# Optimization experiments

Hardware: AMD Instinct MI355X
Metric: run time of the kernel (lower is better)

## Reference

```python
"""Two layers of a hybrid diffusion / flow-matching backbone over latent tokens with an un-noised context prefix.

Each layer (same weights for context and latent tokens):
  adaLN-modulated half-step SwiGLU FFN (macaron 1)
  adaLN-modulated parallel token mixing: one combined input projection feeding
    A) bidirectional chunkwise mLSTM (2-D axial rotary on latent q/k, context scan state carried into latent scans)
    B) 2-D neighbourhood attention (8x16 clamped window, learned 2-D relative bias) plus all context keys in one softmax
    C) bidirectional RG-LRU after a centred width-4 depthwise conv (context scan state carried into latent scans)
    each branch projected to D_MODEL, merged by per-channel sigmoid gates from the input, one output projection
  adaLN-modulated half-step SwiGLU FFN (macaron 2)
then a final RMSNorm on the latent stream.

Inputs: x (BATCH, SEQ, D_MODEL), c (BATCH, D_MODEL), ctx (BATCH, CTX_LEN, D_MODEL), c_ctx (D_MODEL,),
per-layer parameters stacked on a leading DEPTH axis. Output: (BATCH, SEQ, D_MODEL).
"""
import jax, jax.numpy as jnp
from jax import lax

D_MODEL = 2048
BATCH = 4
SEQ = 2048
DEPTH = 2

GRID_W = 64
CTX_LEN = 256
EPS = 1e-6
D_FF = (11 * D_MODEL) // 4
N_MOD = 9
BRANCH_W = D_MODEL // 2
N_BRANCH = 3
M_HEADS = 4
M_HEAD_DIM = BRANCH_W // M_HEADS
M_CHUNK = 64
ROPE_BASE = 10000.0
NA_HEADS = 8
NA_HEAD_DIM = BRANCH_W // NA_HEADS
NA_KH = 8
NA_KW = 16
LRU_BLOCKS = 8
LRU_BLOCK_DIM = BRANCH_W // LRU_BLOCKS
LRU_CONV = 4
LRU_C = 8.0
IN_SPLITS = (BRANCH_W, BRANCH_W, BRANCH_W, BRANCH_W, 4 * M_HEADS, BRANCH_W, BRANCH_W, BRANCH_W, BRANCH_W, BRANCH_W, N_BRANCH * D_MODEL)
P_IN = sum(IN_SPLITS)


def rmsnorm(x, g):
    xf = x.astype(jnp.float32)
    y = xf * lax.rsqrt(jnp.mean(xf * xf, axis=-1, keepdims=True) + EPS)
    return (y * g.astype(jnp.float32)).astype(x.dtype)


def adaln(x, g, shift, scale):
    return rmsnorm(x, g) * (1 + scale) + shift


def swiglu(h, w_in, w_out):
    gte, up = jnp.split(h @ w_in, 2, axis=-1)
    return (jax.nn.silu(gte) * up) @ w_out


def split_cols(p):
    idx, acc = [], 0
    for s in IN_SPLITS[:-1]:
        acc += s
        idx.append(acc)
    return jnp.split(p, idx, axis=-1)


def rope_2d(t, prow, pcol):
    half = t.shape[-1] // 2

    def rot(u, pos):
        nf = u.shape[-1] // 2
        inv = ROPE_BASE ** (-jnp.arange(nf, dtype=jnp.float32) / nf)
        ang = pos.astype(jnp.float32)[:, None] * inv[None, :]
        cos = jnp.cos(ang)[None, :, None, :]
        sin = jnp.sin(ang)[None, :, None, :]
        u1, u2 = u[..., :nf], u[..., nf:]
        return jnp.concatenate([u1 * cos - u2 * sin, u1 * sin + u2 * cos], axis=-1)

    return jnp.concatenate([rot(t[..., :half], prow), rot(t[..., half:], pcol)], axis=-1)


def _to_chunks(t):
    b, l, h = t.shape[:3]
    t = t.reshape((b, l // M_CHUNK, M_CHUNK, h) + t.shape[3:])
    return jnp.swapaxes(jnp.moveaxis(t, 1, 0), 2, 3)


def mlstm_scan(q, k, v, i_pre, f_pre, state, need_out):
    """Chunkwise mLSTM with exponential input gate, sigmoid forget gate and max stabiliser.
    q,k,v: (B, L, H, dh) f32; i_pre, f_pre: (B, L, H) f32; state = (C (B,H,dh,dh), n (B,H,dh), m (B,H))."""
    b, l, h, dh = q.shape
    tril = jnp.tril(jnp.ones((M_CHUNK, M_CHUNK), dtype=bool))

    def step(carry, inp):
        c_mem, n_mem, m_prev = carry
        qc, kc, vc, ic, lf = inp
        cum = jnp.cumsum(lf, axis=-1)
        logw = jnp.where(tril, cum[..., :, None] - cum[..., None, :] + ic[..., None, :], -jnp.inf)
        m_row = jnp.maximum(cum + m_prev[..., None], jnp.max(logw, axis=-1))
        m_new = m_row[..., -1]
        w_state = jnp.exp(cum[..., -1:] - cum + ic - m_new[..., None])
        decay = jnp.exp(cum[..., -1] + m_prev - m_new)
        c_new = decay[..., None, None] * c_mem + jnp.einsum('bhs,bhsv,bhsk->bhvk', w_state, vc, kc)
        n_new = decay[..., None] * n_mem + jnp.einsum('bhs,bhsk->bhk', w_state, kc)
        if not need_out:
            return (c_new, n_new, m_new), None
        inter = jnp.exp(cum + m_prev[..., None] - m_row)
        sc = jnp.einsum('bhtk,bhsk->bhts', qc, kc) * jnp.exp(logw - m_row[..., None])
        num = inter[..., None] * jnp.einsum('bhvk,bhtk->bhtv', c_mem, qc) + jnp.einsum('bhts,bhsv->bhtv', sc, vc)
        den = inter * jnp.einsum('bhk,bhtk->bht', n_mem, qc) + jnp.sum(sc, axis=-1)
        hid = num / jnp.maximum(jnp.abs(den), jnp.exp(-m_row))[..., None]
        return (c_new, n_new, m_new), hid

    xs = (_to_chunks(q), _to_chunks(k), _to_chunks(v), _to_chunks(i_pre), _to_chunks(jax.nn.log_sigmoid(f_pre)))
    state, hs = lax.scan(step, state, xs)
    if need_out:
        hs = jnp.transpose(hs, (1, 0, 3, 2, 4)).reshape(b, l, h, dh)
    return hs, state


def _flip(t):
    return jnp.flip(t, axis=1)


def mlstm_branch(q, k, v, o, g, qc, kc, vc, oc, gc, b_i, b_f, gn, prow, pcol, need_ctx_out):
    f32 = jnp.float32
    b, l = q.shape[:2]
    lc = qc.shape[1]
    heads = lambda t: t.reshape(t.shape[0], t.shape[1], M_HEADS, M_HEAD_DIM).astype(f32)
    kscale = M_HEAD_DIM ** -0.5
    q = rope_2d(heads(q), prow, pcol)
    k = rope_2d(heads(k), prow, pcol) * kscale
    v = heads(v)
    qc, kc, vc = heads(qc), heads(kc) * kscale, heads(vc)
    g = g.astype(f32).reshape(b, l, 2, 2, M_HEADS)
    gc = gc.astype(f32).reshape(b, lc, 2, 2, M_HEADS)
    zero = (jnp.zeros((b, M_HEADS, M_HEAD_DIM, M_HEAD_DIM), f32), jnp.zeros((b, M_HEADS, M_HEAD_DIM), f32),
            jnp.full((b, M_HEADS), -jnp.inf, f32))
    outs, outs_c = [], []
    for d in range(2):
        fl = _flip if d == 1 else (lambda t: t)
        hc_d, st = mlstm_scan(fl(qc), fl(kc), fl(vc), fl(gc[:, :, d, 0] + b_i[d]), fl(gc[:, :, d, 1] + b_f[d]), zero, need_ctx_out)
        hx_d, _ = mlstm_scan(fl(q), fl(k), fl(v), fl(g[:, :, d, 0] + b_i[d]), fl(g[:, :, d, 1] + b_f[d]), st, True)
        outs.append(fl(hx_d))
        if need_ctx_out:
            outs_c.append(fl(hc_d))

    def finish(hsum, og):
        hn = hsum * lax.rsqrt(jnp.mean(hsum * hsum, axis=-1, keepdims=True) + EPS)
        hn = hn.reshape(hn.shape[0], hn.shape[1], BRANCH_W) * gn.astype(f32)
        return (jax.nn.sigmoid(og.astype(f32)) * hn).astype(og.dtype)

    y = finish(outs[0] + outs[1], o)
    yc = finish(outs_c[0] + outs_c[1], oc) if need_ctx_out else None
    return y, yc


def na_branch(q, k, v, qc, kc, vc, rpb, need_ctx_out):
    f32 = jnp.float32
    b, l = q.shape[:2]
    rows = l // GRID_W
    kh = min(NA_KH, rows)
    scale = NA_HEAD_DIM ** -0.5
    grid = lambda t: t.reshape(b, rows, GRID_W, NA_HEADS, NA_HEAD_DIM)
    heads = lambda t: t.reshape(t.shape[0], t.shape[1], NA_HEADS, NA_HEAD_DIM)
    qg, kg, vg = grid(q), grid(k), grid(v)
    qc, kc, vc = heads(qc), heads(kc), heads(vc)
    r = jnp.arange(rows)
    row_idx = jnp.clip(r - kh // 2, 0, rows - kh)[:, None] + jnp.arange(kh)[None, :]
    k_win = kg[:, row_idx]
    v_win = vg[:, row_idx]
    col = jnp.arange(GRID_W)
    col_start = jnp.clip(col - NA_KW // 2, 0, GRID_W - NA_KW)
    col_ok = (col[None, :] >= col_start[:, None]) & (col[None, :] < col_start[:, None] + NA_KW)
    dr = row_idx - r[:, None] + (NA_KH - 1)
    dc = jnp.clip(col[None, :] - col[:, None], -(NA_KW - 1), NA_KW - 1) + (NA_KW - 1)
    bias = rpb[:, dr[:, None, :, None], dc[None, :, None, :]].astype(f32)
    bias = jnp.where(col_ok[None, None, :, None, :], bias, -jnp.inf)
    s_win = jnp.einsum('brqhd,brjkhd->bhrqjk', qg, k_win).astype(f32) * scale + bias
    s_ctx = jnp.einsum('brqhd,bchd->bhrqc', qg, kc).astype(f32) * scale
    nwin = kh * GRID_W
    s = jnp.concatenate([s_win.reshape(b, NA_HEADS, rows, GRID_W, nwin), s_ctx], axis=-1)
    p = jax.nn.softmax(s, axis=-1).astype(v.dtype)
    p_win = p[..., :nwin].reshape(b, NA_HEADS, rows, GRID_W, kh, GRID_W)
    out = jnp.einsum('bhrqjk,brjkhd->brqhd', p_win, v_win) + jnp.einsum('bhrqc,bchd->brqhd', p[..., nwin:], vc)
    out = out.reshape(b, l, BRANCH_W)
    if not need_ctx_out:
        return out, None
    sc = jnp.einsum('bqhd,bkhd->bhqk', qc, kc).astype(f32) * scale
    pc = jax.nn.softmax(sc, axis=-1).astype(vc.dtype)
    outc = jnp.einsum('bhqk,bkhd->bqhd', pc, vc).reshape(b, qc.shape[1], BRANCH_W)
    return out, outc


def dwconv(x, w, bias):
    l = x.shape[1]
    xp = jnp.pad(x, ((0, 0), ((LRU_CONV - 1) // 2, LRU_CONV // 2), (0, 0)))
    y = xp[:, 0:l] * w[0]
    for j in range(1, LRU_CONV):
        y = y + xp[:, j:j + l] * w[j]
    return y + bias


def rglru_coeffs(xb, w_a, b_a, w_x, b_x, lam):
    f32 = jnp.float32
    b, l = xb.shape[:2]
    xf = xb.astype(f32)
    xg = xf.reshape(b, l, LRU_BLOCKS, LRU_BLOCK_DIM)
    r = jax.nn.sigmoid(jnp.einsum('blgi,ngij->blngj', xg, w_a.astype(f32)).reshape(b, l, 2, BRANCH_W) + b_a.astype(f32))
    i = jax.nn.sigmoid(jnp.einsum('blgi,ngij->blngj', xg, w_x.astype(f32)).reshape(b, l, 2, BRANCH_W) + b_x.astype(f32))
    log_a = -LRU_C * r * jax.nn.softplus(-lam.astype(f32))
    a = jnp.exp(log_a)
    u = jnp.sqrt(-jnp.expm1(2.0 * log_a)) * i * xf[:, :, None, :]
    return a, u


def linear_scan(a, u, h0):
    acum, ucum = lax.associative_scan(lambda e1, e2: (e1[0] * e2[0], e2[0] * e1[1] + e2[1]), (a, u), axis=1)
    return ucum + acum * h0[:, None, :]


def lru_branch(xb, gate, xbc, gatec, conv_w, conv_b, w_a, b_a, w_x, b_x, lam, need_ctx_out):
    f32 = jnp.float32
    b = xb.shape[0]
    a, u = rglru_coeffs(dwconv(xb, conv_w, conv_b), w_a, b_a, w_x, b_x, lam)
    ac, uc = rglru_coeffs(dwconv(xbc, conv_w, conv_b), w_a, b_a, w_x, b_x, lam)
    zero = jnp.zeros((b, BRANCH_W), f32)
    hc_f = linear_scan(ac[:, :, 0], uc[:, :, 0], zero)
    hc_b = _flip(linear_scan(_flip(ac[:, :, 1]), _flip(uc[:, :, 1]), zero))
    h_f = linear_scan(a[:, :, 0], u[:, :, 0], hc_f[:, -1])
    h_b = _flip(linear_scan(_flip(a[:, :, 1]), _flip(u[:, :, 1]), hc_b[:, 0]))
    y = ((h_f + h_b) * jax.nn.gelu(gate.astype(f32))).astype(gate.dtype)
    yc = ((hc_f + hc_b) * jax.nn.gelu(gatec.astype(f32))).astype(gatec.dtype) if need_ctx_out else None
    return y, yc


def merge_branches(ys, gcols, w_branch, w_out):
    b, l = gcols.shape[:2]
    stacked = jnp.stack(ys, axis=2)
    proj = jnp.einsum('blnw,nwd->blnd', stacked, w_branch)
    gates = jax.nn.sigmoid(gcols.reshape(b, l, N_BRANCH, D_MODEL))
    return jnp.sum(gates * proj, axis=2) @ w_out


def mixer(hx, hc, w_in, b_i, b_f, gn, rpb, conv_w, conv_b, w_a, b_a, w_x, b_x, lam, w_branch, w_out, prow, pcol, need_ctx_out):
    mq, mk, mv, mo, mg, nq, nk, nv, lx, lg, gx = split_cols(hx @ w_in)
    mqc, mkc, mvc, moc, mgc, nqc, nkc, nvc, lxc, lgc, gxc = split_cols(hc @ w_in)
    y_m, yc_m = mlstm_branch(mq, mk, mv, mo, mg, mqc, mkc, mvc, moc, mgc, b_i, b_f, gn, prow, pcol, need_ctx_out)
    y_n, yc_n = na_branch(nq, nk, nv, nqc, nkc, nvc, rpb, need_ctx_out)
    y_l, yc_l = lru_branch(lx, lg, lxc, lgc, conv_w, conv_b, w_a, b_a, w_x, b_x, lam, need_ctx_out)
    y = merge_branches([y_m, y_n, y_l], gx, w_branch, w_out)
    yc = merge_branches([yc_m, yc_n, yc_l], gxc, w_branch, w_out) if need_ctx_out else None
    return y, yc


def setup_inputs(seed: int = 0) -> dict:
    key = jax.random.key(seed)
    ks = jax.random.split(key, 28)
    f32 = jnp.float32

    def nrm(k, shape, s):
        return jax.random.normal(k, shape, f32) * s

    def gain(k, shape):
        return 1.0 + nrm(k, shape, 0.1)

    a0 = jax.random.uniform(ks[26], (DEPTH, 2, BRANCH_W), f32, 0.9, 0.999)
    return {
        "x": nrm(ks[0], (BATCH, SEQ, D_MODEL), 1.0),
        "c": nrm(ks[1], (BATCH, D_MODEL), 1.0),
        "ctx": nrm(ks[2], (BATCH, CTX_LEN, D_MODEL), 1.0),
        "c_ctx": nrm(ks[3], (D_MODEL,), 1.0),
        "w_mod": nrm(ks[4], (DEPTH, D_MODEL, N_MOD * D_MODEL), 0.5 * D_MODEL ** -0.5),
        "b_mod": nrm(ks[5], (DEPTH, N_MOD * D_MODEL), 0.02),
        "norm_ffn1": gain(ks[6], (DEPTH, D_MODEL)),
        "norm_mix": gain(ks[7], (DEPTH, D_MODEL)),
        "norm_ffn2": gain(ks[8], (DEPTH, D_MODEL)),
        "ffn1_w_in": nrm(ks[9], (DEPTH, D_MODEL, 2 * D_FF), D_MODEL ** -0.5),
        "ffn1_w_out": nrm(ks[10], (DEPTH, D_FF, D_MODEL), D_FF ** -0.5),
        "ffn2_w_in": nrm(ks[11], (DEPTH, D_MODEL, 2 * D_FF), D_MODEL ** -0.5),
        "ffn2_w_out": nrm(ks[12], (DEPTH, D_FF, D_MODEL), D_FF ** -0.5),
        "w_in": nrm(ks[13], (DEPTH, D_MODEL, P_IN), D_MODEL ** -0.5),
        "mlstm_b_i": nrm(ks[14], (DEPTH, 2, M_HEADS), 0.1),
        "mlstm_b_f": jnp.linspace(3.0, 6.0, M_HEADS, dtype=f32) + nrm(ks[15], (DEPTH, 2, M_HEADS), 0.1),
        "mlstm_gn": gain(ks[16], (DEPTH, BRANCH_W)),
        "na_rpb": nrm(ks[17], (DEPTH, NA_HEADS, 2 * NA_KH - 1, 2 * NA_KW - 1), 0.5),
        "lru_conv_w": nrm(ks[18], (DEPTH, LRU_CONV, BRANCH_W), LRU_CONV ** -0.5),
        "lru_conv_b": nrm(ks[19], (DEPTH, BRANCH_W), 0.02),
        "lru_w_a": nrm(ks[20], (DEPTH, 2, LRU_BLOCKS, LRU_BLOCK_DIM, LRU_BLOCK_DIM), LRU_BLOCK_DIM ** -0.5),
        "lru_b_a": nrm(ks[21], (DEPTH, 2, BRANCH_W), 0.02),
        "lru_w_x": nrm(ks[22], (DEPTH, 2, LRU_BLOCKS, LRU_BLOCK_DIM, LRU_BLOCK_DIM), LRU_BLOCK_DIM ** -0.5),
        "lru_b_x": nrm(ks[23], (DEPTH, 2, BRANCH_W), 0.02),
        "lru_lambda": jnp.log(a0) - jnp.log1p(-a0),
        "w_branch": nrm(ks[24], (DEPTH, N_BRANCH, BRANCH_W, D_MODEL), BRANCH_W ** -0.5),
        "w_out": nrm(ks[25], (DEPTH, D_MODEL, D_MODEL), D_MODEL ** -0.5),
        "norm_final": gain(ks[27], (D_MODEL,)),
    }


def reference(x, c, ctx, c_ctx, w_mod, b_mod, norm_ffn1, norm_mix, norm_ffn2, ffn1_w_in, ffn1_w_out, ffn2_w_in, ffn2_w_out,
              w_in, mlstm_b_i, mlstm_b_f, mlstm_gn, na_rpb, lru_conv_w, lru_conv_b, lru_w_a, lru_b_a, lru_w_x, lru_b_x,
              lru_lambda, w_branch, w_out, norm_final):
    l = x.shape[1]
    pos = jnp.arange(l)
    prow, pcol = pos // GRID_W, pos % GRID_W
    c_act = jax.nn.silu(c)
    cc_act = jax.nn.silu(c_ctx)
    xc = ctx
    for li in range(DEPTH):
        last = li == DEPTH - 1
        mod = (c_act @ w_mod[li] + b_mod[li])[:, None, :]
        modc = (cc_act @ w_mod[li] + b_mod[li])[None, None, :]
        sh1, sc1, g1, sh2, sc2, g2, sh3, sc3, g3 = jnp.split(mod, N_MOD, axis=-1)
        csh1, csc1, cg1, csh2, csc2, cg2, csh3, csc3, cg3 = jnp.split(modc, N_MOD, axis=-1)
        x = x + 0.5 * g1 * swiglu(adaln(x, norm_ffn1[li], sh1, sc1), ffn1_w_in[li], ffn1_w_out[li])
        xc = xc + 0.5 * cg1 * swiglu(adaln(xc, norm_ffn1[li], csh1, csc1), ffn1_w_in[li], ffn1_w_out[li])
        y, yc = mixer(adaln(x, norm_mix[li], sh2, sc2), adaln(xc, norm_mix[li], csh2, csc2), w_in[li],
                      mlstm_b_i[li], mlstm_b_f[li], mlstm_gn[li], na_rpb[li], lru_conv_w[li], lru_conv_b[li],
                      lru_w_a[li], lru_b_a[li], lru_w_x[li], lru_b_x[li], lru_lambda[li], w_branch[li], w_out[li],
                      prow, pcol, not last)
        x = x + g2 * y
        x = x + 0.5 * g3 * swiglu(adaln(x, norm_ffn2[li], sh3, sc3), ffn2_w_in[li], ffn2_w_out[li])
        if not last:
            xc = xc + cg2 * yc
            xc = xc + 0.5 * cg3 * swiglu(adaln(xc, norm_ffn2[li], csh3, csc3), ffn2_w_in[li], ffn2_w_out[li])
    return rmsnorm(x, norm_final)
```

## Files before the change

### kernel.hip

```cpp
#include <hip/hip_runtime.h>
#include <cstdio>
#include <cstdint>

#define LAS __attribute__((address_space(3)))
typedef _Float16 f16;
typedef _Float16 f16x8 __attribute__((ext_vector_type(8)));
typedef _Float16 f16x4 __attribute__((ext_vector_type(4)));
typedef _Float16 f16x2 __attribute__((ext_vector_type(2)));
typedef float f32x4 __attribute__((ext_vector_type(4)));
typedef float f32x2 __attribute__((ext_vector_type(2)));
typedef unsigned u32x4 __attribute__((ext_vector_type(4)));
typedef unsigned u32x2 __attribute__((ext_vector_type(2)));

#ifndef PHSEL
#define PHSEL 0xFFFFF
#endif
#ifndef MK_ONE_LAUNCH
#define MK_ONE_LAUNCH 1
#endif

constexpr int D = 2048, NB = 4, SEQ = 2048, CTXL = 256, DEPTH = 2, DFF = 5632, BW = 1024;
constexpr int ML = NB * SEQ, MC = NB * CTXL, MT = ML + MC;
constexpr int NMODC = 9 * D;
constexpr int PIN_SRC = 15376;
constexpr int NPIN = 15616;
constexpr int LDP = 15360;
constexpr int PQ = 0, PK = 1024, PV = 2048, PO = 3072, NQ = 4096, NK = 5120, NV = 6144, LX = 7168, LG = 8192, GX = 9216;
constexpr float EPS = 1e-6f;

constexpr size_t MiB = 1u << 20;
constexpr size_t WS_CTL = 0;
constexpr size_t WS_MOD = 1 * MiB;
constexpr size_t WS_ROPE = 2 * MiB;
constexpr size_t WS_G = 3 * MiB;
constexpr size_t WS_W = 4 * MiB;
constexpr size_t WL_W1 = 0, WL_W2 = 44 * MiB, WL_W3 = 66 * MiB, WL_W4 = 110 * MiB, WL_WIN = 132 * MiB, WL_WBR = 193 * MiB, WL_WOUT = 205 * MiB, WL_SIZE = 213 * MiB;
constexpr size_t WS_X = WS_W + 2 * WL_SIZE;
constexpr size_t WS_H = WS_X + 72 * MiB;
constexpr size_t WS_P = WS_H + 36 * MiB;
constexpr size_t WS_Y = WS_P + 270 * MiB;
constexpr size_t WS_HMD = WS_Y + 54 * MiB;
constexpr size_t WS_LA = WS_HMD + 72 * MiB;
constexpr size_t WS_LU = WS_LA + 72 * MiB;
constexpr size_t WS_HL = WS_LU + 72 * MiB;
constexpr size_t WS_MF = WS_LA;
constexpr size_t WS_MH = WS_LU;
constexpr size_t WS_WLRU = WS_HL + 72 * MiB;
constexpr size_t WS_LSUM = WS_WLRU + 2 * MiB;
constexpr size_t WS_GS = WS_LSUM + 3 * MiB;
constexpr size_t WS_END = WS_GS + 2 * MiB;

constexpr int LDS_BYTES = 147456;
constexpr int LDS_MISC = 147200;

__device__ __forceinline__ unsigned pk_f16(float lo, float hi) { f32x2 v = {lo, hi}; f16x2 h = __builtin_convertvector(v, f16x2); return __builtin_bit_cast(unsigned, h); }
__device__ __forceinline__ float wave_sum(float v) {
#pragma unroll
    for (int o = 1; o < 64; o <<= 1) v += __shfl_xor(v, o);
    return v;
}
__device__ __forceinline__ float wave_max(float v) {
#pragma unroll
    for (int o = 1; o < 64; o <<= 1) v = fmaxf(v, __shfl_xor(v, o));
    return v;
}
__device__ __forceinline__ float sigmoidf_(float x) { return 1.0f / (1.0f + __expf(-x)); }
__device__ __forceinline__ float siluf_(float x) { return x / (1.0f + __expf(-x)); }
__device__ __forceinline__ float gelu_tanh_(float x) { const float z = 0.7978845608028654f * (x + 0.044715f * x * x * x); const float e = __expf(2.0f * z); return 0.5f * x * (1.0f + (1.0f - 2.0f / (e + 1.0f))); }
#define LDS_WAIT() asm volatile("s_waitcnt lgkmcnt(0)" ::: "memory")
__device__ __forceinline__ f32x4 mfma16(f16x8 a, f16x8 b, f32x4 c) { return __builtin_amdgcn_mfma_f32_16x16x32_f16(a, b, c, 0, 0, 0); }

typedef __fp16 fp16x4v __attribute__((__vector_size__(8)));
__device__ __forceinline__ f16x4 lds_tr4(const LAS f16* p) { return __builtin_bit_cast(f16x4, __builtin_amdgcn_ds_read_tr16_b64_v4f16((LAS fp16x4v*)p)); }

#define XB_TMO      128
#define XB_XCNT(j)  (256  + 64 * (j))
#define XB_XSUB(j)  (1280 + 64 * (j))
#define XB_XGEN(j)  (2304 + 64 * (j))
#define XB_TOP      3328
#define XB_TOPGEN   3392
#define XCD_BAR_WORDS 3456
#define XB_SPIN_CAP (1u << 25)
__device__ __forceinline__ unsigned xb_ld(unsigned* p)              { return __hip_atomic_load(p, __ATOMIC_RELAXED, __HIP_MEMORY_SCOPE_AGENT); }
__device__ __forceinline__ unsigned xb_add(unsigned* p, unsigned v) { return __hip_atomic_fetch_add(p, v, __ATOMIC_RELAXED, __HIP_MEMORY_SCOPE_AGENT); }
__device__ __forceinline__ unsigned xb_xcc_id() { return (unsigned)__builtin_amdgcn_s_getreg((3 << 11) | 20) & 0xFu; }
#define XB_SPIN(cond, bar) do { unsigned _sp = 0; while (cond) { __builtin_amdgcn_s_sleep(1); \
    if ((++_sp & 255u) == 0u) { if (xb_ld(&(bar)[XB_TMO])) break; if (_sp > XB_SPIN_CAP) { atomicAdd(&(bar)[XB_TMO], 1u); break; } } } } while (0)
struct XcdBarrier { unsigned* bar; unsigned x; volatile LAS unsigned* st; };
__device__ __forceinline__ XcdBarrier xcd_barrier_post(unsigned* bar, volatile LAS unsigned* st) {
    XcdBarrier b; b.bar = bar; b.x = xb_xcc_id(); b.st = st;
    if (threadIdx.x == 0) (void)xb_add(&bar[XB_XCNT(b.x)], 1u);
    return b;
}
__device__ __forceinline__ void xcd_barrier_complete(unsigned* bar, unsigned x, unsigned& nloc, unsigned& nx) {
    const unsigned G = gridDim.x * gridDim.y * gridDim.z;
    unsigned sum, cnt, mine, sp = 0u;
    for (;;) {
        sum = 0u; cnt = 0u; mine = 0u;
#pragma unroll
        for (unsigned j = 0; j < 16; ++j) { const unsigned c = xb_ld(&bar[XB_XCNT(j)]); sum += c; cnt += (c > 0u) ? 1u : 0u; mine = (j == x) ? c : mine; }
        if (sum == G) break;
        __builtin_amdgcn_s_sleep(1);
        if ((++sp & 255u) == 0u) { if (xb_ld(&bar[XB_TMO])) break; if (sp > XB_SPIN_CAP) { atomicAdd(&bar[XB_TMO], 1u); break; } }
    }
    nloc = mine > 0u ? mine : 1u; nx = cnt > 0u ? cnt : 1u;
}
__device__ __forceinline__ void xcd_barrier(const XcdBarrier& b) {
    asm volatile("s_waitcnt vmcnt(0)" ::: "memory");
    __syncthreads();
    if (threadIdx.x == 0) {
        unsigned* bar = b.bar;
        __builtin_amdgcn_s_waitcnt(0);
        unsigned nloc = b.st[0], nx = b.st[1];
        if (nloc == 0u) { xcd_barrier_complete(bar, b.x, nloc, nx); b.st[0] = nloc; b.st[1] = nx; }
        const unsigned old = xb_add(&bar[XB_XSUB(b.x)], 1u);
        const unsigned gen = old / nloc;
        if (old + 1u == (gen + 1u) * nloc) {
            __builtin_amdgcn_fence(__ATOMIC_RELEASE, "agent");
            asm volatile("s_waitcnt vmcnt(0)" ::: "memory");
            const unsigned og = xb_add(&bar[XB_TOP], 1u);
            const unsigned tg = og / nx;
            if (og + 1u == (tg + 1u) * nx) xb_add(&bar[XB_TOPGEN], 1u);
            else XB_SPIN(xb_ld(&bar[XB_TOPGEN]) == tg, bar);
            __builtin_amdgcn_fence(__ATOMIC_ACQUIRE, "agent");
            xb_add(&bar[XB_XGEN(b.x)], 1u);
            asm volatile("s_waitcnt vmcnt(0)" ::: "memory");
        } else {
            XB_SPIN(xb_ld(&bar[XB_XGEN(b.x)]) == gen, bar);
            __builtin_amdgcn_fence(__ATOMIC_ACQUIRE, "agent");
            asm volatile("s_waitcnt vmcnt(0)" ::: "memory");
        }
    }
    __syncthreads();
}

namespace pg8 {
constexpr int BM = 256, BK = 64, HALF = 128, HTB = HALF * BK * 2, STAGE_BYTES = 8 * HTB, NXCD = 8, WGM = 8;
__host__ __device__ __forceinline__ int lds_byte(int r, int c) { const int st = (r >> 4) * 2 + (c >> 5), rr = r & 15, cc = c & 31, ob = rr * 64 + cc * 2; return st * 1024 + (ob ^ (((ob >> 9) & 1) << 5)); }
__host__ __device__ __forceinline__ void stage_rc(int b, int& R, int& C) { const int st = b / 1024, sb = b % 1024, swz = sb ^ (((sb >> 9) & 1) << 5); R = (st >> 1) * 16 + swz / 64; C = (st & 1) * 32 + (swz % 64) / 2; }
__host__ __device__ __forceinline__ int perm32(int rho) { const int n = rho >> 4, i = rho & 15; return 8 * (i >> 2) + 4 * n + (i & 3); }
struct Unit { int pm, pn; };
struct Gemm { const f16* A; const f16* Bt; int M, N, K; };
struct StaticOrder {
    int nM, nN, nwg, G, c;
    __host__ __device__ void init(int M, int N, int G_, int c_) { nM = M / BM; nN = N / BM; nwg = nM * nN; G = G_; c = c_; }
    __host__ __device__ bool next(int i, Unit& u) const {
        const long L = (long)i * G + c; if (L >= nwg) return false;
        int wgid = (int)L; { const int q = nwg / NXCD, r = nwg % NXCD, xcd = wgid % NXCD, off = wgid / NXCD; wgid = (xcd < r ? xcd * (q + 1) : r * (q + 1) + (xcd - r) * q) + off; }
        const int nig = WGM * nN, gid = wgid / nig, fm = gid * WGM, gsz = (nM - fm) < WGM ? (nM - fm) : WGM;
        u.pm = fm + ((wgid % nig) % gsz); u.pn = (wgid % nig) / gsz; return true;
    }
    __device__ __forceinline__ void a_ready(const Unit&) const {}
    __device__ __forceinline__ void done(const Unit&) const {}
};
template <class Epi, class Sched, bool ALIGN_EPI = false, bool SP2 = false>
__device__ __forceinline__ void gemm_phase(LAS unsigned char* lds, const Gemm g, const Sched& S, const Epi& E, const int tid) {
    const int wid = __builtin_amdgcn_readfirstlane(tid >> 6), lane = tid & 63, wr = wid >> 2, wc = wid & 3, fr = lane & 15, fq = lane >> 4;
    const int K = g.K, nt = K / BK;
    unsigned voffA[2], voffB[2];
#pragma unroll
    for (int i = 0; i < 2; ++i) { int R, C; stage_rc(tid * 16 + i * 8192, R, C); const int Rb = Epi::PERM ? ((R & ~31) + perm32(R & 31)) : R;
        voffA[i] = (unsigned)(R * K + C) * 2u; voffB[i] = (unsigned)(Rb * K + C) * 2u; }
    const size_t kstep = (size_t)(BK * 2);
    const size_t hstep = (size_t)HALF * K * 2;
    const size_t tstep = 2 * hstep;
    const unsigned ldsw = (unsigned)wid * 1024u;
    const int aoff = lds_byte(wr * 64 + fr, fq * 8), boff = lds_byte(wc * 32 + fr, fq * 8);
#define PG8_SA(b, h) (((b) * 2 + (h)) * HTB)
#define PG8_SB(b, h) ((4 + (b) * 2 + (h)) * HTB)
#define PG8_STAGE(bufoff, gbase, voff) do { _Pragma("unroll") for (int _i = 0; _i < 2; ++_i) \
        __builtin_amdgcn_global_load_lds((const unsigned*)((const char*)(gbase) + (voff)[_i]), (LAS unsigned*)(lds + (bufoff) + ldsw + _i * 8192), 16, 0, 0); } while (0)
#define PG8_LDA(dst, b, h) do { _Pragma("unroll") for (int m = 0; m < 4; ++m) _Pragma("unroll") for (int k = 0; k < 2; ++k) dst[m][k] = *(const LAS f16x8*)(lds + PG8_SA(b, h) + aoff + m * 2048 + k * 1024); } while (0)
#define PG8_LDB(dst, b, h) do { _Pragma("unroll") for (int n = 0; n < 2; ++n) _Pragma("unroll") for (int k = 0; k < 2; ++k) dst[n][k] = *(const LAS f16x8*)(lds + PG8_SB(b, h) + boff + n * 2048 + k * 1024); } while (0)
#define PG8_MMA(ai, bj, At, Bt) do { __builtin_amdgcn_s_setprio(1); _Pragma("unroll") for (int m = 0; m < 4; ++m) _Pragma("unroll") for (int n = 0; n < 2; ++n) _Pragma("unroll") for (int k = 0; k < 2; ++k) \
        acc[ai][bj][m][n] = __builtin_amdgcn_mfma_f32_16x16x32_f16(Bt[n][k], At[m][k], acc[ai][bj][m][n], 0, 0, 0); __builtin_amdgcn_s_setprio(0); } while (0)
#define PG8_WAIT_V(n) asm volatile("s_waitcnt vmcnt(" #n ")" ::: "memory")
#define PG8_WAIT_L(n) asm volatile("s_waitcnt lgkmcnt(" #n ")" ::: "memory")
#define PG8_BAR __builtin_amdgcn_s_barrier()
#define PG8_SCHED __builtin_amdgcn_sched_barrier(0)
    Unit cur, nxt; int ui = 0;
    if (!S.next(0, cur)) return;
    f32x4 acc[2][2][4][2];
#pragma unroll
    for (int a = 0; a < 2; ++a)
#pragma unroll
        for (int b = 0; b < 2; ++b)
#pragma unroll
            for (int m = 0; m < 4; ++m)
#pragma unroll
                for (int n = 0; n < 2; ++n) acc[a][b][m][n] = (f32x4){0.f, 0.f, 0.f, 0.f};
    f16x8 At[4][2], B0[2][2], B1[2][2];
    const char* cA = (const char*)g.A + (size_t)cur.pm * tstep; const char* cB = (const char*)g.Bt + (size_t)cur.pn * tstep;
    S.a_ready(cur);
    if constexpr (SP2) {
        PG8_STAGE(PG8_SB(0, 0), cB, voffB); PG8_STAGE(PG8_SB(0, 1), cB + hstep, voffB); PG8_STAGE(PG8_SA(0, 0), cA, voffA); PG8_STAGE(PG8_SA(0, 1), cA + hstep, voffA);
        if (wr == 1) PG8_BAR;
        PG8_WAIT_V(2); PG8_BAR;
        PG8_STAGE(PG8_SB(1, 0), cB + kstep, voffB); PG8_STAGE(PG8_SA(1, 0), cA + kstep, voffA); PG8_STAGE(PG8_SB(1, 1), cB + hstep + kstep, voffB);
        PG8_WAIT_V(6); PG8_BAR;
    } else {
        PG8_STAGE(PG8_SB(0, 0), cB, voffB); PG8_STAGE(PG8_SA(0, 0), cA, voffA); PG8_STAGE(PG8_SB(0, 1), cB + hstep, voffB); PG8_STAGE(PG8_SA(0, 1), cA + hstep, voffA);
        if (wr == 1) PG8_BAR;
        PG8_WAIT_V(4); PG8_BAR;
        PG8_STAGE(PG8_SB(1, 0), cB + kstep, voffB); PG8_STAGE(PG8_SA(1, 0), cA + kstep, voffA); PG8_STAGE(PG8_SB(1, 1), cB + hstep + kstep, voffB);
        PG8_WAIT_V(6); PG8_BAR;
    }
    for (;;) {
        const bool has_next = S.next(ui + 1, nxt);
        const char* nA = has_next ? (const char*)g.A + (size_t)nxt.pm * tstep : cA; const char* nB = has_next ? (const char*)g.Bt + (size_t)nxt.pn * tstep : cB;
        for (int t = 0; t < nt; t += 2) {
            const bool last = (t == nt - 2);
            const char* a1 = cA + (size_t)(t + 1) * kstep;
            const char* a2 = last ? nA : cA + (size_t)(t + 2) * kstep; const char* b2 = last ? nB : cB + (size_t)(t + 2) * kstep;
            const char* a3 = a2 + kstep; const char* b3 = b2 + kstep;
            if (last && has_next) S.a_ready(nxt);
            if constexpr (SP2) {
            PG8_LDB(B0, 0, 0); PG8_LDB(B1, 0, 1); PG8_SCHED; PG8_LDA(At, 0, 0); PG8_STAGE(PG8_SA(1, 1), a1 + hstep, voffA);
            PG8_WAIT_V(8); PG8_WAIT_L(0); PG8_BAR; PG8_MMA(0, 0, At, B0); PG8_MMA(0, 1, At, B1); PG8_BAR; PG8_SCHED;
            PG8_LDA(At, 0, 1); PG8_STAGE(PG8_SB(0, 0), b2, voffB); PG8_STAGE(PG8_SB(0, 1), b2 + hstep, voffB); PG8_STAGE(PG8_SA(0, 0), a2, voffA);
            PG8_WAIT_V(8); PG8_WAIT_L(0); PG8_BAR; PG8_MMA(1, 0, At, B0); PG8_MMA(1, 1, At, B1); PG8_BAR; PG8_SCHED;
            PG8_LDB(B0, 1, 0); PG8_LDB(B1, 1, 1); PG8_SCHED; PG8_LDA(At, 1, 0); PG8_STAGE(PG8_SA(0, 1), a2 + hstep, voffA);
            PG8_WAIT_V(8); PG8_WAIT_L(0); PG8_BAR; PG8_MMA(0, 0, At, B0); PG8_MMA(0, 1, At, B1); PG8_BAR; PG8_SCHED;
            PG8_LDA(At, 1, 1); PG8_STAGE(PG8_SB(1, 0), b3, voffB); PG8_STAGE(PG8_SB(1, 1), b3 + hstep, voffB); PG8_STAGE(PG8_SA(1, 0), a3, voffA);
            PG8_WAIT_V(8); PG8_WAIT_L(0); PG8_BAR; PG8_MMA(1, 0, At, B0); PG8_MMA(1, 1, At, B1); PG8_BAR; PG8_SCHED;
            } else {
            PG8_LDB(B0, 0, 0); PG8_SCHED; PG8_LDA(At, 0, 0); PG8_STAGE(PG8_SA(1, 1), a1 + hstep, voffA);
            PG8_WAIT_L(8); PG8_BAR; PG8_WAIT_L(0); PG8_MMA(0, 0, At, B0); PG8_BAR; PG8_SCHED;
            PG8_LDB(B1, 0, 1); PG8_STAGE(PG8_SB(0, 0), b2, voffB);
            PG8_BAR; PG8_WAIT_L(0); PG8_MMA(0, 1, At, B1); PG8_BAR;
            PG8_LDA(At, 0, 1); PG8_STAGE(PG8_SA(0, 0), a2, voffA);
            PG8_BAR; PG8_WAIT_L(0); PG8_MMA(1, 0, At, B0); PG8_BAR; PG8_SCHED;
            PG8_STAGE(PG8_SB(0, 1), b2 + hstep, voffB);
            PG8_WAIT_V(6); PG8_BAR; PG8_MMA(1, 1, At, B1); PG8_BAR;
            PG8_LDB(B0, 1, 0); PG8_SCHED; PG8_LDA(At, 1, 0); PG8_STAGE(PG8_SA(0, 1), a2 + hstep, voffA);
            PG8_WAIT_L(8); PG8_BAR; PG8_WAIT_L(0); PG8_MMA(0, 0, At, B0); PG8_BAR; PG8_SCHED;
            PG8_LDB(B1, 1, 1); PG8_STAGE(PG8_SB(1, 0), b3, voffB);
            PG8_BAR; PG8_WAIT_L(0); PG8_MMA(0, 1, At, B1); PG8_BAR;
            PG8_LDA(At, 1, 1); PG8_STAGE(PG8_SA(1, 0), a3, voffA);
            PG8_BAR; PG8_WAIT_L(0); PG8_MMA(1, 0, At, B0); PG8_BAR; PG8_SCHED;
            PG8_STAGE(PG8_SB(1, 1), b3 + hstep, voffB);
            PG8_WAIT_V(6); PG8_BAR; PG8_MMA(1, 1, At, B1); PG8_BAR;
            }
        }
        if constexpr (ALIGN_EPI) { if (wr == 0) PG8_BAR; }
        E(acc, cur, wr, wc, fr, fq); S.done(cur);
        if (!has_next) break;
#pragma unroll
        for (int a = 0; a < 2; ++a)
#pragma unroll
            for (int b = 0; b < 2; ++b)
#pragma unroll
                for (int m = 0; m < 4; ++m)
#pragma unroll
                    for (int n = 0; n < 2; ++n) acc[a][b][m][n] = (f32x4){0.f, 0.f, 0.f, 0.f};
        cur = nxt; cA = nA; cB = nB; ++ui;
        if constexpr (ALIGN_EPI) { if (wr == 1) PG8_BAR; }
    }
    PG8_WAIT_V(0);
    if constexpr (!ALIGN_EPI) { if (wr == 0) PG8_BAR; }
    PG8_BAR;
#undef PG8_SA
#undef PG8_SB
#undef PG8_STAGE
#undef PG8_LDA
#undef PG8_LDB
#undef PG8_MMA
#undef PG8_WAIT_V
#undef PG8_WAIT_L
#undef PG8_BAR
#undef PG8_SCHED
}
}
using pg8::Unit;
constexpr int HALF = pg8::HALF, BM = pg8::BM;

struct EpiSwiGLU {
    static constexpr bool PERM = true;
    f16* O;
    __device__ __forceinline__ void operator()(const f32x4 (&acc)[2][2][4][2], const Unit& u, int wr, int wc, int fr, int fq) const {
        asm volatile("" : "+v"(fr), "+v"(fq));
        const int row0 = u.pm * BM + wr * 64 + fr, col0 = u.pn * HALF + wc * 32 + 8 * fq;
#pragma unroll
        for (int ai = 0; ai < 2; ++ai)
#pragma unroll
            for (int m = 0; m < 4; ++m) {
                f16* rowp = O + (size_t)(row0 + ai * HALF + m * 16) * DFF + col0;
                const f32x4 g0 = acc[ai][0][m][0], g1 = acc[ai][0][m][1], u0 = acc[ai][1][m][0], u1 = acc[ai][1][m][1];
                u32x4 w;
                w.x = pk_f16(siluf_(g0[0]) * u0[0], siluf_(g0[1]) * u0[1]); w.y = pk_f16(siluf_(g0[2]) * u0[2], siluf_(g0[3]) * u0[3]);
                w.z = pk_f16(siluf_(g1[0]) * u1[0], siluf_(g1[1]) * u1[1]); w.w = pk_f16(siluf_(g1[2]) * u1[2], siluf_(g1[3]) * u1[3]);
                *(u32x4*)rowp = w;
            }
    }
};
struct EpiResid {
    static constexpr bool PERM = false;
    float* X; const float* modg;
    float coef; const float* XinL; const float* XinC;
    __device__ __forceinline__ void operator()(const f32x4 (&acc)[2][2][4][2], const Unit& u, int wr, int wc, int fr, int fq) const {
        asm volatile("" : "+v"(fr), "+v"(fq));
        const int row0 = u.pm * BM + wr * 64 + fr, col0 = u.pn * BM + wc * 32 + 4 * fq;
        const int bidx = u.pm < 32 ? (u.pm >> 3) : 4;
        const float* gp = modg + (size_t)bidx * NMODC + col0;
        f32x4 gv[2][2];
#pragma unroll
        for (int bj = 0; bj < 2; ++bj)
#pragma unroll
            for (int n = 0; n < 2; ++n) gv[bj][n] = *(const f32x4*)(gp + bj * HALF + n * 16) * coef;
#pragma unroll
        for (int ai = 0; ai < 2; ++ai)
#pragma unroll
            for (int m = 0; m < 4; ++m) { const size_t ro = (size_t)(row0 + ai * HALF + m * 16) * D + col0; float* rowp = X + ro; const float* inp_ = (u.pm < 32 ? XinL : XinC) + ro;
#pragma unroll
                for (int bj = 0; bj < 2; ++bj)
#pragma unroll
                    for (int n = 0; n < 2; ++n) { *(f32x4*)(rowp + bj * HALF + n * 16) = *(const f32x4*)(inp_ + bj * HALF + n * 16) + gv[bj][n] * acc[ai][bj][m][n]; } }
    }
};
struct EpiProj {
    static constexpr bool PERM = true;
    f16* P; float* G; const float* rope;
    __device__ __forceinline__ void operator()(const f32x4 (&acc)[2][2][4][2], const Unit& u, int wr, int wc, int fr, int fq) const {
        asm volatile("" : "+v"(fr), "+v"(fq));
        const int row0 = u.pm * BM + wr * 64 + fr; const int pn = u.pn;
        if (pn == 60) {
            if (wc == 0 && fq < 2) {
#pragma unroll
                for (int ai = 0; ai < 2; ++ai)
#pragma unroll
                    for (int m = 0; m < 4; ++m) { float* gp = G + (size_t)(row0 + ai * HALF + m * 16) * 16 + 8 * fq;
                        *(f32x4*)gp = acc[ai][0][m][0]; *(f32x4*)(gp + 4) = acc[ai][0][m][1]; }
            }
            return;
        }
        const int col0 = pn * BM + wc * 32 + 8 * fq;
        int mode = 0; float scl = 1.0f;
        if (pn < 8) { mode = (u.pm < 32) ? 1 : 2; scl = (pn >= 4) ? 0.0625f : 1.0f; }
        else if (pn >= 12 && pn < 16) mode = 3;
        else if (pn >= 16 && pn < 20) { mode = 2; scl = 0.08838834764831845f; }
        else if (pn >= 32 && pn < 36) mode = 4;
        else if (pn >= 36) mode = 3;
#pragma unroll
        for (int ai = 0; ai < 2; ++ai)
#pragma unroll
            for (int m = 0; m < 4; ++m) {
                const int row = row0 + ai * HALF + m * 16;
                f16* rowp = P + (size_t)row * LDP + col0;
#pragma unroll
                for (int bj = 0; bj < 2; ++bj) {
                    f32x4 v0 = acc[ai][bj][m][0], v1 = acc[ai][bj][m][1];
                    if (mode == 1) {
                        const int t = row & (SEQ - 1); const int pos = bj == 0 ? (t >> 6) : (t & 63);
                        const float* cp = rope + pos * 64 + 16 * wc + 4 * fq;
                        const f32x4 c = *(const f32x4*)cp, s = *(const f32x4*)(cp + 4096);
                        f32x4 o0, o1;
                        o0[0] = v0[0] * c[0] - v0[1] * s[0]; o0[1] = v0[0] * s[0] + v0[1] * c[0];
                        o0[2] = v0[2] * c[1] - v0[3] * s[1]; o0[3] = v0[2] * s[1] + v0[3] * c[1];
                        o1[0] = v1[0] * c[2] - v1[1] * s[2]; o1[1] = v1[0] * s[2] + v1[1] * c[2];
                        o1[2] = v1[2] * c[3] - v1[3] * s[3]; o1[3] = v1[2] * s[3] + v1[3] * c[3];
                        v0 = o0 * scl; v1 = o1 * scl;
                    } else if (mode == 2) { v0 = v0 * scl; v1 = v1 * scl; }
                    else if (mode == 3) {
#pragma unroll
                        for (int e = 0; e < 4; ++e) { v0[e] = sigmoidf_(v0[e]); v1[e] = sigmoidf_(v1[e]); }
                    } else if (mode == 4) {
#pragma unroll
                        for (int e = 0; e < 4; ++e) { v0[e] = gelu_tanh_(v0[e]); v1[e] = gelu_tanh_(v1[e]); }
                    }
                    u32x4 w; w.x = pk_f16(v0[0], v0[1]); w.y = pk_f16(v0[2], v0[3]); w.z = pk_f16(v1[0], v1[1]); w.w = pk_f16(v1[2], v1[3]);
                    *(u32x4*)(rowp + bj * HALF) = w;
                }
            }
    }
};
template <int MODE> struct EpiGate {
    static constexpr bool PERM = true;
    const f16* gate;
    float* MF; f16* MH;
    __device__ __forceinline__ void operator()(const f32x4 (&acc)[2][2][4][2], const Unit& u, int wr, int wc, int fr, int fq) const {
        asm volatile("" : "+v"(fr), "+v"(fq));
        const int row0 = u.pm * BM + wr * 64 + fr, col0 = u.pn * BM + wc * 32 + 8 * fq;
#pragma unroll
        for (int ai = 0; ai < 2; ++ai)
#pragma unroll
            for (int m = 0; m < 4; ++m) {
                const int row = row0 + ai * HALF + m * 16;
#pragma unroll
                for (int bj = 0; bj < 2; ++bj) {
                    const f16x8 gh = *(const f16x8*)(gate + (size_t)row * LDP + col0 + bj * HALF);
                    float* mp = MF + (size_t)row * D + col0 + bj * HALF;
                    f32x4 v0 = acc[ai][bj][m][0], v1 = acc[ai][bj][m][1];
#pragma unroll
                    for (int e = 0; e < 4; ++e) { v0[e] *= (float)gh[e]; v1[e] *= (float)gh[4 + e]; }
                    if (MODE >= 1) { v0 = v0 + *(const f32x4*)mp; v1 = v1 + *(const f32x4*)(mp + 4); }
                    if (MODE <= 1) { *(f32x4*)mp = v0; *(f32x4*)(mp + 4) = v1; }
                    else { u32x4 w; w.x = pk_f16(v0[0], v0[1]); w.y = pk_f16(v0[2], v0[3]); w.z = pk_f16(v1[0], v1[1]); w.w = pk_f16(v1[2], v1[3]);
                        *(u32x4*)(MH + (size_t)row * D + col0 + bj * HALF) = w; }
                }
            }
    }
};

struct Args { const float* in[28]; float* out; unsigned char* ws; int ph_lo, ph_hi; };
struct Frame {
    LAS unsigned char* lds; int tid, lane, wave, G, bid;
    float* out; unsigned char* ws;
};
typedef const Args __attribute__((address_space(4)))* KArgs;
__device__ __forceinline__ KArgs kargs() { return (KArgs)__builtin_amdgcn_kernarg_segment_ptr(); }
__device__ __forceinline__ const float* inp(int k) { return kargs()->in[k]; }
extern __shared__ __attribute__((aligned(16))) unsigned char lds_raw[];
__device__ __forceinline__ Frame make_frame() {
    Frame F; F.lds = (LAS unsigned char*)lds_raw; int t = threadIdx.x; asm volatile("" : "+v"(t));
    F.tid = t; F.lane = F.tid & 63; F.wave = __builtin_amdgcn_readfirstlane(F.tid >> 6);
    int g = gridDim.x, b = blockIdx.x; asm volatile("" : "+s"(g), "+s"(b)); F.G = g; F.bid = b;
    KArgs ka = kargs(); asm volatile("" : "+s"(ka)); F.out = ka->out; F.ws = ka->ws; return F;
}
#define UNI(x) __builtin_amdgcn_readfirstlane(x)
#define WSP(T, off) ((T*)(F.ws + (off)))

__device__ __forceinline__ void transpose_item(const float* W, int ldw, int k0, int srccol, f16* WT, int Kdim, int drow0, LAS float* scr, int lane) {
#pragma unroll 8
    for (int i = 0; i < 32; ++i) { const int kk = 2 * i + (lane >> 5); scr[kk * 33 + (lane & 31)] = srccol >= 0 ? W[(size_t)(k0 + kk) * ldw + srccol] : 0.0f; }
    LDS_WAIT();
    const int c = lane & 7;
#pragma unroll
    for (int j = 0; j < 4; ++j) { const int n = (lane >> 3) + 8 * j; const LAS float* s = scr + (8 * c) * 33 + n;
        u32x4 o; o.x = pk_f16(s[0 * 33], s[1 * 33]); o.y = pk_f16(s[2 * 33], s[3 * 33]); o.z = pk_f16(s[4 * 33], s[5 * 33]); o.w = pk_f16(s[6 * 33], s[7 * 33]);
        *(u32x4*)(WT + (size_t)(drow0 + n) * Kdim + k0 + 8 * c) = o; }
    LDS_WAIT();
}
__device__ __forceinline__ int win_src(int dr) {
    if (dr < 2048) { const int base = dr < 1024 ? 0 : 1024, w = dr & 1023, h = w >> 8, x = w & 255, bj = x >> 7, within = x & 127, i = within >> 1, e = within & 1; return base + h * 256 + bj * 128 + e * 64 + i; }
    if (dr < 4096) return dr;
    if (dr < 15360) return dr + 16;
    const int w = dr - 15360; return w < 16 ? 4096 + w : -1;
}
template <int MAP> __device__ __forceinline__ int dest_row(int c) {
    if (MAP == 0) return c;
    if (MAP == 1) { const int bj = c >= DFF ? 1 : 0, j = c - bj * DFF; return (j >> 7) * 256 + bj * 128 + (j & 127); }
    if (c < 2048) { const int base = c & 1024, x = c & 255, hh = (c >> 8) & 3, bj = x >> 7, within = x & 127, e = within >> 6, i = within & 63; return base + hh * 256 + bj * 128 + 2 * i + e; }
    if (c < 4096) return c;
    if (c < 4112) return 15360 + (c - 4096);
    return c - 16;
}
template <int MAP> __device__ __forceinline__ void transpose_item2(const float* W, int ldw, int k0, int c0, f16* WT, int Kdim, LAS float* scr, int lane) {
    const int col4 = (lane & 7) * 4; const bool cv = c0 + col4 < ldw;
    f32x4 v[8];
#pragma unroll
    for (int it = 0; it < 8; ++it) { const int r = it * 8 + (lane >> 3); v[it] = cv ? *(const f32x4*)(W + (size_t)(k0 + r) * ldw + c0 + col4) : (f32x4){0.f, 0.f, 0.f, 0.f}; }
#pragma unroll
    for (int it = 0; it < 8; ++it) { const int r = it * 8 + (lane >> 3); LAS float* d = scr + r * 33 + col4; d[0] = v[it].x; d[1] = v[it].y; d[2] = v[it].z; d[3] = v[it].w; }
    LDS_WAIT();
    const int c = lane & 7;
#pragma unroll
    for (int j = 0; j < 4; ++j) { const int n = (lane >> 3) + 8 * j; const LAS float* sp = scr + (8 * c) * 33 + n;
        u32x4 o; o.x = pk_f16(sp[0 * 33], sp[1 * 33]); o.y = pk_f16(sp[2 * 33], sp[3 * 33]); o.z = pk_f16(sp[4 * 33], sp[5 * 33]); o.w = pk_f16(sp[6 * 33], sp[7 * 33]);
        if (c0 + n < ldw) *(u32x4*)(WT + (size_t)dest_row<MAP>(c0 + n) * Kdim + k0 + 8 * c) = o; }
    LDS_WAIT();
}
__device__ __forceinline__ void phase_prologue() {
    Frame F = make_frame();
    const int gw = F.bid * 8 + F.wave, NGW = F.G * 8;
    const int gt = F.bid * 512 + F.tid, NGT = F.G * 512;
    { float* rope = WSP(float, WS_ROPE);
      for (int i = gt; i < 4096; i += NGT) { const int pos = i >> 6, j = i & 63; const float inv = powf(10000.0f, -(float)j / 64.0f); const float a = (float)pos * inv; rope[i] = cosf(a); rope[4096 + i] = sinf(a); }
      for (int l = 0; l < DEPTH; ++l) { u32x4* z = (u32x4*)(F.ws + WS_W + (size_t)l * WL_SIZE + WL_WIN + (size_t)15376 * D * 2);
          for (int i = gt; i < 240 * D * 2 / 16; i += NGT) z[i] = (u32x4){0u, 0u, 0u, 0u}; } }
    LAS float* scr = (LAS float*)(F.lds + F.wave * 16384);
    LAS float* sa = (LAS float*)(F.lds + F.wave * 16384 + 8448);
    constexpr int I_MOD = DEPTH * 72 * 8;
    constexpr int I_W1 = 32 * 352, I_W2 = 88 * 64, I_WIN = 32 * 481, I_WBR = 3 * 16 * 64, I_WOUT = 32 * 64, I_LRU = 256;
    constexpr int PER_L = 2 * I_W1 + 2 * I_W2 + I_WIN + I_WBR + I_WOUT + I_LRU;
    for (int it = gw; it < I_MOD + DEPTH * PER_L; it += NGW) {
        if (it < I_MOD) {
            const int l = it / 576, r = it % 576, cg = r >> 3, kr = r & 7, n0 = cg * 256 + 4 * F.lane, k0 = kr * 256;
            for (int i = F.lane; i < 5 * 256; i += 64) { const int bi = i >> 8, k = i & 255; const float c = bi < 4 ? inp(1)[bi * D + k0 + k] : inp(3)[k0 + k]; sa[i] = siluf_(c); }
            LDS_WAIT();
            const float* Wm = inp(4) + (size_t)l * D * NMODC + (size_t)k0 * NMODC + n0;
            f32x4 acc[5];
#pragma unroll
            for (int bi = 0; bi < 5; ++bi) acc[bi] = (f32x4){0.f, 0.f, 0.f, 0.f};
#pragma unroll 8
            for (int kk = 0; kk < 256; ++kk) { const f32x4 w = __builtin_nontemporal_load((const f32x4*)(Wm + (size_t)kk * NMODC));
#pragma unroll
                for (int bi = 0; bi < 5; ++bi) acc[bi] = acc[bi] + w * sa[bi * 256 + kk]; }
            if (kr == 0) { const f32x4 bm = *(const f32x4*)(inp(5) + (size_t)l * NMODC + n0);
#pragma unroll
                for (int bi = 0; bi < 5; ++bi) acc[bi] = acc[bi] + bm; }
#pragma unroll
            for (int bi = 0; bi < 5; ++bi) { float* mp = WSP(float, WS_MOD) + ((size_t)l * 5 + bi) * NMODC + n0;
#pragma unroll
                for (int e = 0; e < 4; ++e) __hip_atomic_fetch_add(mp + e, acc[bi][e], __ATOMIC_RELAXED, __HIP_MEMORY_SCOPE_AGENT); }
            LDS_WAIT();
            continue;
        }
        const int itw = it - I_MOD; const int l = itw / PER_L; int r = itw % PER_L;
        unsigned char* wl = F.ws + WS_W + (size_t)l * WL_SIZE;
        if (r < 2 * I_W1) { const int which = r / I_W1; r %= I_W1;
            transpose_item2<1>(inp(which ? 11 : 9) + (size_t)l * D * 2 * DFF, 2 * DFF, (r / 352) * 64, (r % 352) * 32, (f16*)(wl + (which ? WL_W3 : WL_W1)), D, scr, F.lane); continue; }
        r -= 2 * I_W1;
        if (r < 2 * I_W2) { const int which = r / I_W2; r %= I_W2;
            transpose_item2<0>(inp(which ? 12 : 10) + (size_t)l * DFF * D, D, (r / 64) * 64, (r % 64) * 32, (f16*)(wl + (which ? WL_W4 : WL_W2)), DFF, scr, F.lane); continue; }
        r -= 2 * I_W2;
        if (r < I_WIN) { transpose_item2<2>(inp(13) + (size_t)l * D * PIN_SRC, PIN_SRC, (r / 481) * 64, (r % 481) * 32, (f16*)(wl + WL_WIN), D, scr, F.lane); continue; }
        r -= I_WIN;
        if (r < I_WBR) { const int n = r / 1024; r %= 1024;
            transpose_item2<0>(inp(25) + ((size_t)l * 3 + n) * BW * D, D, (r / 64) * 64, (r % 64) * 32, (f16*)(wl + WL_WBR) + (size_t)n * D * BW, BW, scr, F.lane); continue; }
        r -= I_WBR;
        if (r < I_WOUT) { transpose_item2<0>(inp(26) + (size_t)l * D * D, D, (r / 64) * 64, (r % 64) * 32, (f16*)(wl + WL_WOUT), D, scr, F.lane); continue; }
        r -= I_WOUT;
        { const int mat = r >> 7, ng = (r >> 3) & 15, kb = (r >> 2) & 1, nb = r & 3;
          transpose_item2<0>(inp(mat ? 22 : 20) + ((size_t)l * 16 + ng) * 128 * 128, 128, kb * 64, nb * 32, WSP(f16, WS_WLRU) + (((size_t)l * 2 + mat) * 16 + ng) * 128 * 128, 128, scr, F.lane); }
    }
}

__device__ __forceinline__ void phase_adaln(int li_v, int which_v) {
    Frame F = make_frame(); const int li = UNI(li_v), which = UNI(which_v);
    const float* gain = inp(6 + which) + (size_t)li * D; const int chunk_shift = 3 * which; const int M = (which == 2 && li == DEPTH - 1) ? ML : MT;
    const int gw = F.bid * 8 + F.wave, NGW = F.G * 8;
    const bool first = li == 0 && which == 0;
    const float* XL = first ? inp(0) : WSP(float, WS_X); const float* XC = first ? inp(2) - (size_t)ML * D : WSP(float, WS_X); f16* H = WSP(f16, WS_H);
    for (int row = gw; row < M; row += NGW) {
        const float* X = row < ML ? XL : XC;
        const int bidx = row < ML ? row / SEQ : 4;
        const float* modb = WSP(float, WS_MOD) + ((size_t)li * 5 + bidx) * NMODC + chunk_shift * D;
        const f32x4* xr = (const f32x4*)(X + (size_t)row * D) + F.lane;
        f32x4 v[8]; float ss = 0.f;
#pragma unroll
        for (int j = 0; j < 8; ++j) { v[j] = xr[64 * j]; ss += (v[j].x * v[j].x + v[j].y * v[j].y) + (v[j].z * v[j].z + v[j].w * v[j].w); }
        const float rstd = rsqrtf(wave_sum(ss) * (1.0f / D) + EPS);
        u32x2* o = (u32x2*)(H + (size_t)row * D) + F.lane;
#pragma unroll
        for (int j = 0; j < 8; ++j) { const int c = (64 * j + F.lane) * 4;
            const f32x4 g = *(const f32x4*)(gain + c), sh = *(const f32x4*)(modb + c), sc = *(const f32x4*)(modb + D + c);
            const f32x4 y = v[j] * rstd * g * (sc + 1.0f) + sh;
            u32x2 w; w.x = pk_f16(y.x, y.y); w.y = pk_f16(y.z, y.w); o[64 * j] = w; }
    }
}
__device__ __forceinline__ void phase_final() {
    Frame F = make_frame();
    const int gw = F.bid * 8 + F.wave, NGW = F.G * 8;
    const float* X = WSP(float, WS_X); const float* gain = inp(27);
    for (int row = gw; row < ML; row += NGW) {
        const f32x4* xr = (const f32x4*)(X + (size_t)row * D) + F.lane;
        f32x4 v[8]; float ss = 0.f;
#pragma unroll
        for (int j = 0; j < 8; ++j) { v[j] = xr[64 * j]; ss += (v[j].x * v[j].x + v[j].y * v[j].y) + (v[j].z * v[j].z + v[j].w * v[j].w); }
        const float rstd = rsqrtf(wave_sum(ss) * (1.0f / D) + EPS);
        f32x4* o = (f32x4*)(F.out + (size_t)row * D) + F.lane;
#pragma unroll
        for (int j = 0; j < 8; ++j) { const int c = (64 * j + F.lane) * 4; o[64 * j] = v[j] * rstd * *(const f32x4*)(gain + c); }
    }
}

__device__ __forceinline__ void phase_lru_a(int li_v) {
    Frame F = make_frame(); const int li = UNI(li_v);
    LAS float* xc = (LAS float*)F.lds;
    const f16* P = WSP(f16, WS_P); float* LA = WSP(float, WS_LA); float* LU = WSP(float, WS_LU);
    const float* cw = inp(18) + (size_t)li * 4 * BW; const float* cb = inp(19) + (size_t)li * BW;
    const float* wa = inp(20) + (size_t)li * 2 * 8 * 128 * 128; const float* ba = inp(21) + (size_t)li * 2 * BW;
    const float* wx = inp(22) + (size_t)li * 2 * 8 * 128 * 128; const float* bx = inp(23) + (size_t)li * 2 * BW;
    const float* lam = inp(24) + (size_t)li * 2 * BW;
    for (int it = F.bid; it < MT / 8; it += F.G) {
        const int row0 = it * 8;
        int sbeg, send; if (row0 < ML) { sbeg = (row0 / SEQ) * SEQ; send = sbeg + SEQ; } else { sbeg = ML + ((row0 - ML) / CTXL) * CTXL; send = sbeg + CTXL; }
        for (int i = F.tid; i < 8 * BW; i += 512) { const int tt = i >> 10, ch = i & 1023, row = row0 + tt;
            float y = cb[ch];
#pragma unroll
            for (int j = 0; j < 4; ++j) { const int rr = row + j - 1; if (rr >= sbeg && rr < send) y += cw[j * BW + ch] * (float)P[(size_t)rr * LDP + LX + ch]; }
            xc[i] = y; }
        __syncthreads();
#pragma unroll 1
        for (int q = 0; q < 4; ++q) {
            const int o = q * 512 + F.tid, n = o >> 10, ch = o & 1023, g = ch >> 7, j = ch & 127;
            const float* wap = wa + ((size_t)(n * 8 + g) * 128) * 128 + j; const float* wxp = wx + ((size_t)(n * 8 + g) * 128) * 128 + j;
            float aa[8], ax[8];
#pragma unroll
            for (int t = 0; t < 8; ++t) { aa[t] = 0.f; ax[t] = 0.f; }
#pragma unroll 4
            for (int i = 0; i < 128; ++i) { const float w1 = wap[i * 128], w2 = wxp[i * 128];
#pragma unroll
                for (int t = 0; t < 8; ++t) { const float xv = xc[t * 1024 + g * 128 + i]; aa[t] += xv * w1; ax[t] += xv * w2; } }
            const float bav = ba[n * BW + ch], bxv = bx[n * BW + ch]; const float lm = lam[n * BW + ch];
            const float sp = log1pf(expf(-lm));
#pragma unroll
            for (int t = 0; t < 8; ++t) { const float r = sigmoidf_(aa[t] + bav), ig = sigmoidf_(ax[t] + bxv);
                const float log_a = -8.0f * r * sp; const float a = expf(log_a); const float uu = sqrtf(-expm1f(2.0f * log_a)) * ig * xc[t * 1024 + ch];
                LA[((size_t)(row0 + t) * 2 + n) * BW + ch] = a; LU[((size_t)(row0 + t) * 2 + n) * BW + ch] = uu; }
        }
        __syncthreads();
    }
}
__device__ __forceinline__ void lru_scan_item(Frame& F, int item) {
    const int idx = item * 512 + F.tid;
    const int ch = idx & 1023, dir = (idx >> 10) & 1, b = idx >> 11;
    const float* LA = WSP(float, WS_LA); const float* LU = WSP(float, WS_LU); float* HL = WSP(float, WS_HL);
    float h = 0.f;
#pragma unroll 1
    for (int seg = 0; seg < 2; ++seg) {
        const int base = seg == 0 ? ML + b * CTXL : b * SEQ, len = seg == 0 ? CTXL : SEQ;
#pragma unroll 8
        for (int s = 0; s < len; ++s) { const int row = base + (dir ? len - 1 - s : s); const size_t o = ((size_t)row * 2 + dir) * BW + ch;
            h = LA[o] * h + LU[o]; HL[((size_t)dir * MT + row) * BW + ch] = h; }
    }
}


template <int PASS> __device__ __forceinline__ void lru_unit(Frame& F, int li, int unit) {
    const int g = unit & 7, seg = (unit >> 3) % 36, b = unit / 288;
    const bool isctx = seg < 4; const int row0 = isctx ? ML + b * CTXL + seg * 64 : b * SEQ + (seg - 4) * 64;
    const int sbeg = isctx ? ML + b * CTXL : b * SEQ, send = sbeg + (isctx ? CTXL : SEQ);
    LAS f16* Xc = (LAS f16*)F.lds;
    LAS float* Hs = (LAS float*)(F.lds + 17408);
    const f16* P = WSP(f16, WS_P); float* SUM = WSP(float, WS_LSUM);
    const int lane = F.lane, wave = F.wave, fr = lane & 15, fq = lane >> 4, tid = F.tid;
    { const float* cw = inp(18) + (size_t)li * 4 * BW + g * 128; const float* cb = inp(19) + (size_t)li * BW + g * 128;
#pragma unroll
      for (int it = 0; it < 2; ++it) { const int id = it * 512 + tid, t = id >> 4, c8 = (id & 15) * 8; const int row = row0 + t;
          float y[8];
#pragma unroll
          for (int e = 0; e < 8; ++e) y[e] = cb[c8 + e];
#pragma unroll
          for (int j = 0; j < 4; ++j) { const int rr = row + j - 1; if (rr >= sbeg && rr < send) { const f16x8 xv = *(const f16x8*)(P + (size_t)rr * LDP + LX + g * 128 + c8);
#pragma unroll
                  for (int e = 0; e < 8; ++e) y[e] += cw[j * BW + c8 + e] * (float)xv[e]; } }
          u32x4 w; w.x = pk_f16(y[0], y[1]); w.y = pk_f16(y[2], y[3]); w.z = pk_f16(y[4], y[5]); w.w = pk_f16(y[6], y[7]);
          *(LAS u32x4*)(Xc + t * 136 + c8) = w; } }
    __syncthreads();
#pragma unroll 1
    for (int q = 0; q < 2; ++q) {
        const int c = wave * 2 + q, n = c >> 3, jt = c & 7, ch = g * 128 + 16 * jt + fr;
        const f16* wt = WSP(f16, WS_WLRU) + ((((size_t)li * 2 + 0) * 2 + n) * 8 + g) * 128 * 128 + (size_t)(16 * jt + fr) * 128 + 8 * fq;
        f16x8 wa[4], wx[4];
#pragma unroll
        for (int ks = 0; ks < 4; ++ks) { wa[ks] = *(const f16x8*)(wt + 32 * ks); wx[ks] = *(const f16x8*)(wt + (size_t)2 * 8 * 128 * 128 + 32 * ks); }
        const float bav = inp(21)[(size_t)li * 2 * BW + n * BW + ch], bxv = inp(23)[(size_t)li * 2 * BW + n * BW + ch];
        const float sp = log1pf(expf(-inp(24)[(size_t)li * 2 * BW + n * BW + ch]));
        float carry = 0.f, aprod = 1.f;
        if (PASS == 1) {
            const float* sb = SUM + ((size_t)b * 36 * 2 + n) * 2048 + ch * 2;
            const int cnt = n == 0 ? seg : (isctx ? 3 - seg : 39 - seg);
            f32x2 pv[9];
#pragma unroll
            for (int e = 0; e < 9; ++e) { const int p = fq * 9 + e; const int s2 = n == 0 ? p : (isctx ? 3 - p : (p < 4 ? 3 - p : 39 - p));
                pv[e] = (f32x2){1.f, 0.f}; if (p < cnt) pv[e] = *(const f32x2*)(sb + (size_t)s2 * 4096); }
            float Al = 1.f, Ul = 0.f;
#pragma unroll
            for (int e = 0; e < 9; ++e) { Ul = Ul * pv[e].x + pv[e].y; Al *= pv[e].x; }
#pragma unroll
            for (int gg = 0; gg < 4; ++gg) { const float Ag = __shfl(Al, gg * 16 + fr), Ug = __shfl(Ul, gg * 16 + fr); carry = carry * Ag + Ug; }
        }
#pragma unroll 1
        for (int k = 0; k < 4; ++k) {
            const int tt = n ? 3 - k : k;
            f32x4 racc = (f32x4){0.f, 0.f, 0.f, 0.f}, iacc = (f32x4){0.f, 0.f, 0.f, 0.f};
#pragma unroll
            for (int ks = 0; ks < 4; ++ks) { const f16x8 a = *(const LAS f16x8*)(Xc + (16 * tt + fr) * 136 + 32 * ks + 8 * fq); racc = mfma16(a, wa[ks], racc); iacc = mfma16(a, wx[ks], iacc); }
            float av_[4], uv_[4];
#pragma unroll
            for (int r = 0; r < 4; ++r) { const int t = 16 * tt + 4 * fq + r; const float rg = sigmoidf_(racc[r] + bav), ig = sigmoidf_(iacc[r] + bxv);
                const float log_a = -8.0f * rg * sp; av_[r] = expf(log_a); uv_[r] = sqrtf(-expm1f(2.0f * log_a)) * ig * (float)Xc[t * 136 + 16 * jt + fr]; }
            float Al = 1.f, Ul = 0.f;
#pragma unroll
            for (int rr = 0; rr < 4; ++rr) { const int r = n ? 3 - rr : rr; Ul = Ul * av_[r] + uv_[r]; Al *= av_[r]; }
            float preA = 1.f, preU = 0.f, totA = 1.f, totU = 0.f;
#pragma unroll
            for (int gg = 0; gg < 4; ++gg) { const int gsrc = n ? 3 - gg : gg; const float Ag = __shfl(Al, gsrc * 16 + fr), Ug = __shfl(Ul, gsrc * 16 + fr);
                const bool before = n ? (gsrc > fq) : (gsrc < fq);
                if (before) { preU = preU * Ag + Ug; preA *= Ag; }
                totU = totU * Ag + Ug; totA *= Ag; }
            float hrun = carry * preA + preU;
#pragma unroll
            for (int rr = 0; rr < 4; ++rr) { const int r = n ? 3 - rr : rr; hrun = av_[r] * hrun + uv_[r];
                if (PASS == 1) Hs[(n * 64 + 16 * tt + 4 * fq + r) * 128 + 16 * jt + fr] = hrun; }
            carry = carry * totA + totU; aprod *= totA;
        }
        if (PASS == 0 && fq == 0) { f32x2 v = {aprod, carry}; *(f32x2*)(SUM + (((size_t)b * 36 + seg) * 2 + n) * 2048 + ch * 2) = v; }
    }
    __syncthreads();
    if (PASS == 1) {
        f16* Y = WSP(f16, WS_Y) + (size_t)2 * MT * BW;
#pragma unroll
        for (int it = 0; it < 2; ++it) { const int id = it * 512 + tid, t = id >> 4, c8 = (id & 15) * 8; const int row = row0 + t;
            const f16x8 gg = *(const f16x8*)(P + (size_t)row * LDP + LG + g * 128 + c8);
            float y[8];
#pragma unroll
            for (int e = 0; e < 8; ++e) y[e] = (Hs[t * 128 + c8 + e] + Hs[(64 + t) * 128 + c8 + e]) * (float)gg[e];
            u32x4 w; w.x = pk_f16(y[0], y[1]); w.y = pk_f16(y[2], y[3]); w.z = pk_f16(y[4], y[5]); w.w = pk_f16(y[6], y[7]);
            *(u32x4*)(Y + (size_t)row * BW + g * 128 + c8) = w; }
        __syncthreads();
    }
}

__device__ __forceinline__ void na_unit(Frame& F, int li, int unit) {
    const bool lat = unit < 1024; const int uu = lat ? unit : unit - 1024;
    const int h = uu & 7, rr = (uu >> 3) & (lat ? 31 : 3), b = uu >> (lat ? 8 : 5);
    const f16* P = WSP(f16, WS_P); f16* Y = WSP(f16, WS_Y) + (size_t)1 * MT * BW;
    const float* rpb = inp(17) + ((size_t)li * 8 + h) * 15 * 31;
    LAS float* qf = (LAS float*)(F.lds + F.wave * 4096);
    LAS float* pj = qf + 128;
    const int npass = lat ? 6 : 4; const int rs = lat ? min(max(rr - 4, 0), 24) : 0;
    for (int qi = 0; qi < 8; ++qi) {
        const int qc = F.wave * 8 + qi;
        const int rowq = lat ? b * SEQ + rr * 64 + qc : ML + b * CTXL + rr * 64 + qc;
        { const f16x2 qv = *(const f16x2*)(P + (size_t)rowq * LDP + NQ + h * 128 + 2 * F.lane); qf[2 * F.lane] = (float)qv[0]; qf[2 * F.lane + 1] = (float)qv[1]; }
        LDS_WAIT();
        const int cs = min(max(qc - 8, 0), 48);
        float sc[6];
#pragma unroll
        for (int p = 0; p < 6; ++p) {
            sc[p] = -INFINITY;
            if (p < npass) {
                int krow_g; float bias = 0.f;
                if (lat && p < 2) { const int jrow = (F.lane >> 4) + 4 * p, kc = cs + (F.lane & 15), kr = rs + jrow; krow_g = b * SEQ + kr * 64 + kc;
                    bias = rpb[(kr - rr + 7) * 31 + (min(max(kc - qc, -15), 15) + 15)]; }
                else { const int ci = (lat ? p - 2 : p) * 64 + F.lane; krow_g = ML + b * CTXL + ci; }
                const f16x8* kp = (const f16x8*)(P + (size_t)krow_g * LDP + NK + h * 128);
                float d = 0.f;
#pragma unroll 4
                for (int i = 0; i < 16; ++i) { const f16x8 kv = kp[i];
#pragma unroll
                    for (int e = 0; e < 8; ++e) d += (float)kv[e] * qf[8 * i + e]; }
                sc[p] = d + bias;
            }
        }
        float mx = sc[0];
#pragma unroll
        for (int p = 1; p < 6; ++p) mx = fmaxf(mx, sc[p]);
        mx = wave_max(mx);
        float sm = 0.f;
#pragma unroll
        for (int p = 0; p < 6; ++p) { sc[p] = p < npass ? __expf(sc[p] - mx) : 0.f; sm += sc[p]; }
        sm = wave_sum(sm); const float inv = 1.0f / sm;
#pragma unroll
        for (int p = 0; p < 6; ++p) if (p < npass) pj[p * 64 + F.lane] = sc[p] * inv;
        LDS_WAIT();
        float a0 = 0.f, a1 = 0.f;
        for (int j = 0; j < npass * 64; ++j) {
            const int p = j >> 6, l = j & 63; int krow_g;
            if (lat && p < 2) { const int jrow = (l >> 4) + 4 * p, kc = cs + (l & 15); krow_g = b * SEQ + (rs + jrow) * 64 + kc; }
            else krow_g = ML + b * CTXL + (lat ? p - 2 : p) * 64 + l;
            const f16x2 vv = *(const f16x2*)(P + (size_t)krow_g * LDP + NV + h * 128 + 2 * F.lane);
            const float pv = pj[j]; a0 += pv * (float)vv[0]; a1 += pv * (float)vv[1];
        }
        *(unsigned*)(Y + (size_t)rowq * BW + h * 128 + 2 * F.lane) = pk_f16(a0, a1);
        LDS_WAIT();
    }
}


__device__ __forceinline__ void na_tile(Frame& F, int li, bool lat, int b, int rr, int i, int h) {
    LAS f16* Vs = (LAS f16*)(F.lds + F.wave * 10240);
    const int lane = F.lane, fr = lane & 15, fq = lane >> 4;
    const f16* P = WSP(f16, WS_P); f16* Y = WSP(f16, WS_Y) + (size_t)1 * MT * BW;
    const float* rpb = inp(17) + ((size_t)li * 8 + h) * 15 * 31;
    const int q0row = lat ? b * SEQ + rr * 64 + 16 * i : ML + b * CTXL + rr * 64 + 16 * i;
    f16x8 qf[4];
#pragma unroll
    for (int ks = 0; ks < 4; ++ks) qf[ks] = *(const f16x8*)(P + (size_t)(q0row + fr) * LDP + NQ + h * 128 + 32 * ks + 8 * fq);
    f32x4 oacc[8];
#pragma unroll
    for (int dt = 0; dt < 8; ++dt) oacc[dt] = (f32x4){0.f, 0.f, 0.f, 0.f};
    float m_run = -INFINITY, l_run = 0.f;
    const int c0 = min(max(16 * i - 8, 0), 32), rs = min(max(rr - 4, 0), 24), qc = 16 * i + fr, cs = min(max(qc - 8, 0), 48);
    const int nblk = lat ? 16 : 8;
#define NA_KEYBASE(blk) ((lat && (blk) < 8) ? b * SEQ + (rs + (blk)) * 64 + c0 : ML + b * CTXL + ((blk) - (lat ? 8 : 0)) * 32)
    f16x8 kreg[2][4], vreg[8];
    { const int kb = NA_KEYBASE(0);
#pragma unroll
      for (int nt = 0; nt < 2; ++nt)
#pragma unroll
          for (int ks = 0; ks < 4; ++ks) kreg[nt][ks] = *(const f16x8*)(P + (size_t)(kb + 16 * nt + fr) * LDP + NK + h * 128 + 32 * ks + 8 * fq);
#pragma unroll
      for (int it = 0; it < 8; ++it) { const int id = it * 64 + lane; vreg[it] = *(const f16x8*)(P + (size_t)(kb + (id >> 4)) * LDP + NV + h * 128 + (id & 15) * 8); } }
#pragma unroll 1
    for (int blk = 0; blk < nblk; ++blk) {
        const bool win = lat && blk < 8;
#pragma unroll
        for (int it = 0; it < 8; ++it) { const int id = it * 64 + lane; *(LAS f16x8*)(Vs + (id >> 4) * 144 + (id & 15) * 8) = vreg[it]; }
        f32x4 sacc[2];
#pragma unroll
        for (int nt = 0; nt < 2; ++nt) { sacc[nt] = (f32x4){0.f, 0.f, 0.f, 0.f};
#pragma unroll
            for (int ks = 0; ks < 4; ++ks) sacc[nt] = mfma16(kreg[nt][ks], qf[ks], sacc[nt]); }
        if (blk + 1 < nblk) {
            const int kb = NA_KEYBASE(blk + 1);
#pragma unroll
            for (int nt = 0; nt < 2; ++nt)
#pragma unroll
                for (int ks = 0; ks < 4; ++ks) kreg[nt][ks] = *(const f16x8*)(P + (size_t)(kb + 16 * nt + fr) * LDP + NK + h * 128 + 32 * ks + 8 * fq);
#pragma unroll
            for (int it = 0; it < 8; ++it) { const int id = it * 64 + lane; vreg[it] = *(const f16x8*)(P + (size_t)(kb + (id >> 4)) * LDP + NV + h * 128 + (id & 15) * 8); }
        }
        float sv[8]; float bm = -INFINITY;
#pragma unroll
        for (int nt = 0; nt < 2; ++nt)
#pragma unroll
            for (int r = 0; r < 4; ++r) { float x = sacc[nt][r];
                if (win) { const int kc = c0 + 16 * nt + 4 * fq + r; const bool valid = kc >= cs && kc < cs + 16; const int dc = min(max(kc - qc + 15, 0), 30);
                    const float bias = rpb[(rs + blk - rr + 7) * 31 + dc]; x = valid ? x + bias : -INFINITY; }
                sv[nt * 4 + r] = x; bm = fmaxf(bm, x); }
        bm = fmaxf(bm, __shfl_xor(bm, 16)); bm = fmaxf(bm, __shfl_xor(bm, 32));
        const float m_new = fmaxf(m_run, bm), alpha = __expf(m_run - m_new);
        float ps = 0.f;
#pragma unroll
        for (int e = 0; e < 8; ++e) { sv[e] = __expf(sv[e] - m_new); ps += sv[e]; }
        ps += __shfl_xor(ps, 16); ps += __shfl_xor(ps, 32);
        l_run = l_run * alpha + ps; m_run = m_new;
        f16x8 pf;
#pragma unroll
        for (int e = 0; e < 8; ++e) pf[e] = (f16)sv[e];
        const LAS f16* vb = Vs + (4 * fq + (fr >> 2)) * 144 + 4 * (fr & 3);
#pragma unroll
        for (int dt = 0; dt < 8; ++dt) { oacc[dt] = oacc[dt] * alpha;
            const f16x4 alo = lds_tr4(vb + 16 * dt), ahi = lds_tr4(vb + 16 * 144 + 16 * dt);
            const f16x8 a = __builtin_shufflevector(alo, ahi, 0, 1, 2, 3, 4, 5, 6, 7);
            oacc[dt] = mfma16(a, pf, oacc[dt]); }
    }
#undef NA_KEYBASE
    const float inv = 1.0f / l_run;
    LAS f16* Ot = Vs;
#pragma unroll
    for (int dt = 0; dt < 8; ++dt) { u32x2 w; w.x = pk_f16(oacc[dt][0] * inv, oacc[dt][1] * inv); w.y = pk_f16(oacc[dt][2] * inv, oacc[dt][3] * inv);
        *(LAS u32x2*)(Ot + fr * 136 + 16 * dt + 4 * fq) = w; }
    { const int row = lane >> 2, seg = lane & 3;
#pragma unroll
      for (int c = 0; c < 4; ++c) { const u32x4 w = *(const LAS u32x4*)(Ot + row * 136 + seg * 32 + c * 8);
          *(u32x4*)(Y + (size_t)(q0row + row) * BW + h * 128 + seg * 32 + c * 8) = w; } }
}

__device__ __forceinline__ void mlstm_unit(Frame& F, int li, int unit, bool ctx_out) {
    const int vs = unit & 7, dir = (unit >> 3) & 1, h = (unit >> 4) & 3, b = unit >> 6;
    LAS float* Cs = (LAS float*)F.lds;
    LAS float* ns = Cs + 32 * 257;
    LAS float* Vs = ns + 256;
    LAS float* Ss = Vs + 64 * 33;
    LAS float* cum = Ss + 64 * 65;
    LAS float* mrow = cum + 64; LAS float* ig = mrow + 64; LAS float* lf = ig + 64; LAS float* inter = lf + 64; LAS float* wst = inter + 64; LAS float* den = wst + 64; LAS float* misc = den + 64;
    LAS f16* Qs = (LAS f16*)(misc + 64);
    LAS f16* Ks = Qs + 64 * 264;
    const f16* P = WSP(f16, WS_P); const float* G = WSP(float, WS_G); float* HMD = WSP(float, WS_HMD) + (size_t)dir * MT * BW;
    const float bi_ = inp(14)[(li * 2 + dir) * 4 + h], bf_ = inp(15)[(li * 2 + dir) * 4 + h];
    for (int i = F.tid; i < 32 * 257 + 256; i += 512) Cs[i] = 0.f;
    if (F.tid == 0) misc[0] = -INFINITY;
    __syncthreads();
    for (int j = 0; j < 36; ++j) {
        const bool isctx = j < 4; const int base = isctx ? ML + b * CTXL : b * SEQ, len = isctx ? CTXL : SEQ, off = isctx ? j * 64 : (j - 4) * 64;
#define MROW(s) (base + (dir ? len - 1 - (off + (s)) : off + (s)))
        for (int i = F.tid; i < 2048; i += 512) { const int s = i >> 5, c8 = i & 31; const size_t ro = (size_t)MROW(s) * LDP + h * 256 + c8 * 8;
            *(LAS f16x8*)(Qs + s * 264 + c8 * 8) = *(const f16x8*)(P + ro + PQ); *(LAS f16x8*)(Ks + s * 264 + c8 * 8) = *(const f16x8*)(P + ro + PK); }
        if (F.tid < 256) { const int s = F.tid >> 2, c8 = F.tid & 3; const f16x8 v = *(const f16x8*)(P + (size_t)MROW(s) * LDP + PV + h * 256 + vs * 32 + c8 * 8);
#pragma unroll
            for (int e = 0; e < 8; ++e) Vs[s * 33 + c8 * 8 + e] = (float)v[e]; }
        if (F.tid < 64) { const int row = MROW(F.tid); ig[F.tid] = G[(size_t)row * 16 + dir * 8 + h] + bi_; const float fp = G[(size_t)row * 16 + dir * 8 + 4 + h] + bf_;
            lf[F.tid] = fminf(fp, 0.f) - log1pf(expf(-fabsf(fp))); }
        __syncthreads();
        if (F.tid == 0) { const float mp = misc[0]; float c = 0.f, R = mp;
            for (int s = 0; s < 64; ++s) { c += lf[s]; cum[s] = c; R = fmaxf(R, ig[s] - c); mrow[s] = c + R; inter[s] = expf(c + mp - (c + R)); }
            const float mn = mrow[63], cl = cum[63];
            for (int s = 0; s < 64; ++s) wst[s] = expf(cl - cum[s] + ig[s] - mn);
            misc[1] = expf(cl + mp - mn); misc[0] = mn; }
        __syncthreads();
        const bool need_out = !isctx || ctx_out;
        if (need_out) {
            for (int i = F.tid; i < 4096; i += 512) { const int t = i >> 6, s = i & 63; float v = 0.f;
                if (s <= t) { float d = 0.f;
#pragma unroll 8
                    for (int k = 0; k < 256; ++k) d += (float)Qs[t * 264 + k] * (float)Ks[s * 264 + k];
                    v = d * expf(cum[t] - cum[s] + ig[s] - mrow[t]); }
                Ss[t * 65 + s] = v; }
            __syncthreads();
            float num[4];
#pragma unroll
            for (int q = 0; q < 4; ++q) { const int i = q * 512 + F.tid, t = i >> 5, v = i & 31; float a = 0.f, bs = 0.f;
#pragma unroll 8
                for (int k = 0; k < 256; ++k) a += Cs[v * 257 + k] * (float)Qs[t * 264 + k];
#pragma unroll 8
                for (int s = 0; s < 64; ++s) bs += Ss[t * 65 + s] * Vs[s * 33 + v];
                num[q] = inter[t] * a + bs; }
            if (F.tid < 64) { const int t = F.tid; float a = 0.f, bs = 0.f;
                for (int k = 0; k < 256; ++k) a += ns[k] * (float)Qs[t * 264 + k];
                for (int s = 0; s < 64; ++s) bs += Ss[t * 65 + s];
                den[t] = inter[t] * a + bs; }
            __syncthreads();
#pragma unroll
            for (int q = 0; q < 4; ++q) { const int i = q * 512 + F.tid, t = i >> 5, v = i & 31;
                HMD[(size_t)MROW(t) * BW + h * 256 + vs * 32 + v] = num[q] / fmaxf(fabsf(den[t]), expf(-mrow[t])); }
        }
        __syncthreads();
        { const float decay = misc[1];
          for (int i = F.tid; i < 8192; i += 512) { const int v = i >> 8, k = i & 255; float a = 0.f;
#pragma unroll 8
              for (int s = 0; s < 64; ++s) a += wst[s] * Vs[s * 33 + v] * (float)Ks[s * 264 + k];
              Cs[v * 257 + k] = decay * Cs[v * 257 + k] + a; }
          if (F.tid < 256) { const int k = F.tid; float a = 0.f;
              for (int s = 0; s < 64; ++s) a += wst[s] * (float)Ks[s * 264 + k];
              ns[k] = decay * ns[k] + a; } }
        __syncthreads();
#undef MROW
    }
}


__device__ __forceinline__ void mlstm_unit2(Frame& F, int li, int unit, bool ctx_out) {
    const int vs = unit & 7, dir = (unit >> 3) & 1, h = (unit >> 4) & 3, b = unit >> 6;
    constexpr int QS = 0, KS = 33792, KT = 67584, VT = 104448, SC = 111360, C16 = 120576, VEC = 145920;
    LAS f16* Qs = (LAS f16*)(F.lds + QS); LAS f16* Ks = (LAS f16*)(F.lds + KS); LAS f16* Kt = (LAS f16*)(F.lds + KT); LAS f16* Vt = (LAS f16*)(F.lds + VT);
    LAS f16* Sc = (LAS f16*)(F.lds + SC); LAS f16* Cs = (LAS f16*)(F.lds + C16);
    LAS float* av = (LAS float*)(F.lds + VEC); LAS float* Rv = av + 64; LAS float* interv = av + 128; LAS float* eneg = av + 192; LAS f16* w16 = (LAS f16*)(av + 256); LAS float* misc = av + 288;
    const f16* P = WSP(f16, WS_P); const float* G = WSP(float, WS_G); float* HMD = WSP(float, WS_HMD) + (size_t)dir * MT * BW;
    const float bi_ = inp(14)[(li * 2 + dir) * 4 + h], bf_ = inp(15)[(li * 2 + dir) * 4 + h];
    const int lane = F.lane, wave = F.wave, fr = lane & 15, fq = lane >> 4, tid = F.tid;
    for (int i = tid; i < 48 * 264; i += 512) Cs[i] = (f16)0.f;
    for (int i = tid; i < 16 * 72; i += 512) Vt[32 * 72 + i] = (i < 64) ? (f16)1.f : (f16)0.f;
    f32x4 Cacc[3][2];
#pragma unroll
    for (int vt = 0; vt < 3; ++vt)
#pragma unroll
        for (int nt = 0; nt < 2; ++nt) Cacc[vt][nt] = (f32x4){0.f, 0.f, 0.f, 0.f};
    float m_prev = -INFINITY;
    __syncthreads();
#pragma unroll 1
    for (int j = 0; j < 36; ++j) {
        const bool isctx = j < 4; const int base = isctx ? ML + b * CTXL : b * SEQ, len = isctx ? CTXL : SEQ, off = isctx ? j * 64 : (j - 4) * 64;
#define MROW(s) (base + (dir ? len - 1 - (off + (s)) : off + (s)))
#pragma unroll
        for (int it = 0; it < 4; ++it) { const int i = it * 512 + tid, s = i >> 5, c8 = i & 31; const size_t ro = (size_t)MROW(s) * LDP + h * 256 + c8 * 8;
            const f16x8 q = *(const f16x8*)(P + ro + PQ), k = *(const f16x8*)(P + ro + PK);
            *(LAS f16x8*)(Qs + s * 264 + c8 * 8) = q; *(LAS f16x8*)(Ks + s * 264 + c8 * 8) = k;
#pragma unroll
            for (int e = 0; e < 8; ++e) Kt[(c8 * 8 + e) * 72 + s] = k[e]; }
        if (tid < 256) { const int s = tid >> 2, c = tid & 3; const f16x8 v = *(const f16x8*)(P + (size_t)MROW(s) * LDP + PV + h * 256 + vs * 32 + c * 8);
#pragma unroll
            for (int e = 0; e < 8; ++e) Vt[(c * 8 + e) * 72 + s] = v[e]; }
        if (wave == 0) {
            const int row = MROW(lane); const float igv = G[(size_t)row * 16 + dir * 8 + h] + bi_; const float fp = G[(size_t)row * 16 + dir * 8 + 4 + h] + bf_;
            float cum = fminf(fp, 0.f) - log1pf(expf(-fabsf(fp)));
#pragma unroll
            for (int d = 1; d < 64; d <<= 1) { const float t = __shfl_up(cum, d); if (lane >= d) cum += t; }
            const float a = igv - cum; float R = a;
#pragma unroll
            for (int d = 1; d < 64; d <<= 1) { const float t = __shfl_up(R, d); if (lane >= d) R = fmaxf(R, t); }
            R = fmaxf(R, m_prev);
            const float mrow = cum + R, m_new = __shfl(mrow, 63), cl = __shfl(cum, 63);
            av[lane] = a; Rv[lane] = R; interv[lane] = expf(m_prev - R); eneg[lane] = expf(-mrow); w16[lane] = (f16)expf(cl + a - m_new);
            if (lane == 0) misc[0] = expf(cl + m_prev - m_new);
            m_prev = m_new;
        }
        __syncthreads();
        const bool need_out = !isctx || ctx_out;
        f32x4 nacc[3];
        if (need_out) {
            if (wave >= 4) {
                const int i = wave - 4; f32x4 sacc[4];
#pragma unroll
                for (int st = 0; st < 4; ++st) sacc[st] = (f32x4){0.f, 0.f, 0.f, 0.f};
#pragma unroll
                for (int ks = 0; ks < 8; ++ks) { const f16x8 a = *(const LAS f16x8*)(Qs + (16 * i + fr) * 264 + 32 * ks + 8 * fq);
#pragma unroll
                    for (int st = 0; st < 4; ++st) if (st <= i) { const f16x8 bq = *(const LAS f16x8*)(Ks + (16 * st + fr) * 264 + 32 * ks + 8 * fq); sacc[st] = mfma16(a, bq, sacc[st]); } }
#pragma unroll
                for (int st = 0; st < 4; ++st) { const int sidx = 16 * st + fr; const float as = av[sidx];
#pragma unroll
                    for (int r = 0; r < 4; ++r) { const int t = 16 * i + 4 * fq + r; const float val = (st <= i && sidx <= t) ? sacc[st][r] * __expf(as - Rv[t]) : 0.f; Sc[t * 72 + sidx] = (f16)val; } }
            } else {
                const int i = wave;
#pragma unroll
                for (int vt = 0; vt < 3; ++vt) nacc[vt] = (f32x4){0.f, 0.f, 0.f, 0.f};
#pragma unroll
                for (int ks = 0; ks < 8; ++ks) { const f16x8 a = *(const LAS f16x8*)(Qs + (16 * i + fr) * 264 + 32 * ks + 8 * fq);
#pragma unroll
                    for (int vt = 0; vt < 3; ++vt) { const f16x8 bc = *(const LAS f16x8*)(Cs + (16 * vt + fr) * 264 + 32 * ks + 8 * fq); nacc[vt] = mfma16(a, bc, nacc[vt]); } }
#pragma unroll
                for (int r = 0; r < 4; ++r) { const float sc_ = interv[16 * i + 4 * fq + r];
#pragma unroll
                    for (int vt = 0; vt < 3; ++vt) nacc[vt][r] *= sc_; }
            }
        }
        __syncthreads();
        if (need_out && wave < 4) {
            const int i = wave;
#pragma unroll
            for (int k2 = 0; k2 < 2; ++k2) { const f16x8 a = *(const LAS f16x8*)(Sc + (16 * i + fr) * 72 + 32 * k2 + 8 * fq);
#pragma unroll
                for (int vt = 0; vt < 3; ++vt) { const f16x8 bv = *(const LAS f16x8*)(Vt + (16 * vt + fr) * 72 + 32 * k2 + 8 * fq); nacc[vt] = mfma16(a, bv, nacc[vt]); } }
#pragma unroll
            for (int r = 0; r < 4; ++r) { const int t = 16 * i + 4 * fq + r; const float dn = __shfl(nacc[2][r], lane & 48); const float inv = 1.0f / fmaxf(fabsf(dn), eneg[t]);
                float* hp = HMD + (size_t)MROW(t) * BW + h * 256 + vs * 32 + fr;
                hp[0] = nacc[0][r] * inv; hp[16] = nacc[1][r] * inv; }
        }
        { const float decay = misc[0];
#pragma unroll
          for (int vt = 0; vt < 3; ++vt)
#pragma unroll
              for (int nt = 0; nt < 2; ++nt) Cacc[vt][nt] = Cacc[vt][nt] * decay;
#pragma unroll
          for (int k2 = 0; k2 < 2; ++k2) { const f16x8 wf = *(const LAS f16x8*)(w16 + 32 * k2 + 8 * fq); f16x8 af[3];
#pragma unroll
              for (int vt = 0; vt < 3; ++vt) af[vt] = *(const LAS f16x8*)(Vt + (16 * vt + fr) * 72 + 32 * k2 + 8 * fq) * wf;
#pragma unroll
              for (int nt = 0; nt < 2; ++nt) { const f16x8 bk = *(const LAS f16x8*)(Kt + (32 * wave + 16 * nt + fr) * 72 + 32 * k2 + 8 * fq);
#pragma unroll
                  for (int vt = 0; vt < 3; ++vt) Cacc[vt][nt] = mfma16(af[vt], bk, Cacc[vt][nt]); } }
#pragma unroll
          for (int vt = 0; vt < 3; ++vt)
#pragma unroll
              for (int nt = 0; nt < 2; ++nt)
#pragma unroll
                  for (int r = 0; r < 4; ++r) Cs[(16 * vt + 4 * fq + r) * 264 + 32 * wave + 16 * nt + fr] = (f16)Cacc[vt][nt][r]; }
        __syncthreads();
#undef MROW
    }
}


__device__ __forceinline__ void mlstm_gate_scan(Frame& F, int li, int seq) {
    const int dir = seq & 1, h = (seq >> 1) & 3, b = seq >> 3, lane = F.lane;
    const float* G = WSP(float, WS_G); float* GS = WSP(float, WS_GS) + (size_t)seq * 36 * 320; float* GD = WSP(float, WS_GS + 3 * 512 * 1024) + seq * 36;
    const float bi_ = inp(14)[(li * 2 + dir) * 4 + h], bf_ = inp(15)[(li * 2 + dir) * 4 + h];
    float m_prev = -INFINITY;
#pragma unroll 1
    for (int j = 0; j < 36; ++j) {
        const bool isctx = j < 4; const int base = isctx ? ML + b * CTXL : b * SEQ, len = isctx ? CTXL : SEQ, off = isctx ? j * 64 : (j - 4) * 64;
        const int row = base + (dir ? len - 1 - (off + lane) : off + lane);
        const float igv = G[(size_t)row * 16 + dir * 8 + h] + bi_; const float fp = G[(size_t)row * 16 + dir * 8 + 4 + h] + bf_;
        float cum = fminf(fp, 0.f) - log1pf(expf(-fabsf(fp)));
#pragma unroll
        for (int d = 1; d < 64; d <<= 1) { const float t = __shfl_up(cum, d); if (lane >= d) cum += t; }
        const float a = igv - cum; float R = a;
#pragma unroll
        for (int d = 1; d < 64; d <<= 1) { const float t = __shfl_up(R, d); if (lane >= d) R = fmaxf(R, t); }
        R = fmaxf(R, m_prev);
        const float mrow = cum + R, m_new = __shfl(mrow, 63), cl = __shfl(cum, 63);
        float* o = GS + j * 320 + lane;
        o[0] = a; o[64] = R; o[128] = expf(m_prev - R); o[192] = expf(-mrow); o[256] = expf(cl + a - m_new);
        if (lane == 0) GD[j] = expf(cl + m_prev - m_new);
        m_prev = m_new;
    }
}

__device__ __forceinline__ void mlstm_unit3(Frame& F, int li, int unit, bool ctx_out) {
    const int vs = unit & 7, dir = (unit >> 3) & 1, h = (unit >> 4) & 3, b = unit >> 6, seq = unit >> 3;
    constexpr int QS = 0, KS = 33792, VS = 67584, SC = 74752, C16 = 83968, VEC = 109312;
    LAS f16* Qs = (LAS f16*)(F.lds + QS); LAS f16* Ks = (LAS f16*)(F.lds + KS); LAS f16* Vs = (LAS f16*)(F.lds + VS);
    LAS f16* Sc = (LAS f16*)(F.lds + SC); LAS f16* Cs = (LAS f16*)(F.lds + C16);
    LAS float* gv = (LAS float*)(F.lds + VEC);
    LAS float* av = gv; LAS float* Rv = gv + 64; LAS float* interv = gv + 128; LAS float* eneg = gv + 192; LAS f16* w16 = (LAS f16*)(gv + 320); LAS float* misc = gv + 352;
    const f16* P = WSP(f16, WS_P); float* HMD = WSP(float, WS_HMD) + (size_t)dir * MT * BW;
    const float* GS = WSP(float, WS_GS) + (size_t)seq * 36 * 320; const float* GD = WSP(float, WS_GS + 3 * 512 * 1024) + seq * 36;
    const int lane = F.lane, wave = F.wave, fr = lane & 15, fq = lane >> 4, tid = F.tid;
    for (int i = tid; i < 48 * 264; i += 512) Cs[i] = (f16)0.f;
    for (int i = tid; i < 64 * 16; i += 512) Vs[(i >> 4) * 56 + 32 + (i & 15)] = ((i & 15) == 0) ? (f16)1.f : (f16)0.f;
    f32x4 Cacc[3][2];
#pragma unroll
    for (int vt = 0; vt < 3; ++vt)
#pragma unroll
        for (int nt = 0; nt < 2; ++nt) Cacc[vt][nt] = (f32x4){0.f, 0.f, 0.f, 0.f};
#define MROWJ(j, s) (((j) < 4 ? ML + b * CTXL : b * SEQ) + (dir ? ((j) < 4 ? CTXL : SEQ) - 1 - (((j) < 4 ? (j) * 64 : ((j) - 4) * 64) + (s)) : ((j) < 4 ? (j) * 64 : ((j) - 4) * 64) + (s)))
    f16x8 qreg[4], kreg[4], vreg; float greg = 0.f, dreg = 0.f;
#define ML_PREFETCH(j) do { \
        _Pragma("unroll") for (int it = 0; it < 4; ++it) { const int i_ = it * 512 + tid, s_ = i_ >> 5, c8_ = i_ & 31; const size_t ro_ = (size_t)MROWJ(j, s_) * LDP + h * 256 + c8_ * 8; \
            qreg[it] = *(const f16x8*)(P + ro_ + PQ); kreg[it] = *(const f16x8*)(P + ro_ + PK); } \
        if (tid < 256) vreg = *(const f16x8*)(P + (size_t)MROWJ(j, tid >> 2) * LDP + PV + h * 256 + vs * 32 + (tid & 3) * 8); \
        if (tid < 320) greg = GS[(j) * 320 + tid]; \
        if (tid == 320) dreg = GD[j]; } while (0)
    ML_PREFETCH(0);
    __syncthreads();
#pragma unroll 1
    for (int j = 0; j < 36; ++j) {
        const bool isctx = j < 4;
#pragma unroll
        for (int it = 0; it < 4; ++it) { const int i = it * 512 + tid, s = i >> 5, c8 = i & 31;
            *(LAS f16x8*)(Qs + s * 264 + c8 * 8) = qreg[it]; *(LAS f16x8*)(Ks + s * 264 + c8 * 8) = kreg[it]; }
        if (tid < 256) *(LAS f16x8*)(Vs + (tid >> 2) * 56 + (tid & 3) * 8) = vreg;
        if (tid < 320) { gv[tid] = greg; if (tid >= 256) w16[tid - 256] = (f16)greg; }
        if (tid == 320) misc[0] = dreg;
        __syncthreads();
        if (j + 1 < 36) ML_PREFETCH(j + 1);
        const bool need_out = !isctx || ctx_out;
        f32x4 nacc[3];
        if (need_out) {
            if (wave >= 4) {
                const int i = wave - 4; f32x4 sacc[4];
#pragma unroll
                for (int st = 0; st < 4; ++st) sacc[st] = (f32x4){0.f, 0.f, 0.f, 0.f};
#pragma unroll
                for (int ks = 0; ks < 8; ++ks) { const f16x8 a = *(const LAS f16x8*)(Qs + (16 * i + fr) * 264 + 32 * ks + 8 * fq);
#pragma unroll
                    for (int st = 0; st < 4; ++st) if (st <= i) { const f16x8 bq = *(const LAS f16x8*)(Ks + (16 * st + fr) * 264 + 32 * ks + 8 * fq); sacc[st] = mfma16(a, bq, sacc[st]); } }
#pragma unroll
                for (int st = 0; st < 4; ++st) { const int sidx = 16 * st + fr; const float as = av[sidx];
#pragma unroll
                    for (int r = 0; r < 4; ++r) { const int t = 16 * i + 4 * fq + r; const float val = (st <= i && sidx <= t) ? sacc[st][r] * __expf(as - Rv[t]) : 0.f; Sc[t * 72 + sidx] = (f16)val; } }
            } else {
                const int i = wave;
#pragma unroll
                for (int vt = 0; vt < 3; ++vt) nacc[vt] = (f32x4){0.f, 0.f, 0.f, 0.f};
#pragma unroll
                for (int ks = 0; ks < 8; ++ks) { const f16x8 a = *(const LAS f16x8*)(Qs + (16 * i + fr) * 264 + 32 * ks + 8 * fq);
#pragma unroll
                    for (int vt = 0; vt < 3; ++vt) { const f16x8 bc = *(const LAS f16x8*)(Cs + (16 * vt + fr) * 264 + 32 * ks + 8 * fq); nacc[vt] = mfma16(a, bc, nacc[vt]); } }
#pragma unroll
                for (int r = 0; r < 4; ++r) { const float sc_ = interv[16 * i + 4 * fq + r];
#pragma unroll
                    for (int vt = 0; vt < 3; ++vt) nacc[vt][r] *= sc_; }
            }
        }
        __syncthreads();
        f16x8 vf[2][3];
#pragma unroll
        for (int k2 = 0; k2 < 2; ++k2)
#pragma unroll
            for (int vt = 0; vt < 3; ++vt) { const LAS f16* p = Vs + (32 * k2 + 8 * fq + (fr >> 2)) * 56 + 16 * vt + 4 * (fr & 3);
                const f16x4 lo = lds_tr4(p), hi = lds_tr4(p + 4 * 56); vf[k2][vt] = __builtin_shufflevector(lo, hi, 0, 1, 2, 3, 4, 5, 6, 7); }
        if (need_out && wave < 4) {
            const int i = wave;
#pragma unroll
            for (int k2 = 0; k2 < 2; ++k2) { const f16x8 a = *(const LAS f16x8*)(Sc + (16 * i + fr) * 72 + 32 * k2 + 8 * fq);
#pragma unroll
                for (int vt = 0; vt < 3; ++vt) nacc[vt] = mfma16(a, vf[k2][vt], nacc[vt]); }
#pragma unroll
            for (int r = 0; r < 4; ++r) { const int t = 16 * i + 4 * fq + r; const float dn = __shfl(nacc[2][r], lane & 48); const float inv = 1.0f / fmaxf(fabsf(dn), eneg[t]);
                float* hp = HMD + (size_t)MROWJ(j, t) * BW + h * 256 + vs * 32 + fr;
                hp[0] = nacc[0][r] * inv; hp[16] = nacc[1][r] * inv; }
        }
        { const float decay = misc[0];
#pragma unroll
          for (int vt = 0; vt < 3; ++vt)
#pragma unroll
              for (int nt = 0; nt < 2; ++nt) Cacc[vt][nt] = Cacc[vt][nt] * decay;
#pragma unroll
          for (int k2 = 0; k2 < 2; ++k2) { const f16x8 wf = *(const LAS f16x8*)(w16 + 32 * k2 + 8 * fq);
#pragma unroll
              for (int nt = 0; nt < 2; ++nt) { const LAS f16* p = Ks + (32 * k2 + 8 * fq + (fr >> 2)) * 264 + 32 * wave + 16 * nt + 4 * (fr & 3);
                  const f16x4 lo = lds_tr4(p), hi = lds_tr4(p + 4 * 264); const f16x8 bk = __builtin_shufflevector(lo, hi, 0, 1, 2, 3, 4, 5, 6, 7);
#pragma unroll
                  for (int vt = 0; vt < 3; ++vt) Cacc[vt][nt] = mfma16(vf[k2][vt] * wf, bk, Cacc[vt][nt]); } }
#pragma unroll
          for (int vt = 0; vt < 3; ++vt)
#pragma unroll
              for (int nt = 0; nt < 2; ++nt)
#pragma unroll
                  for (int r = 0; r < 4; ++r) Cs[(16 * vt + 4 * fq + r) * 264 + 32 * wave + 16 * nt + fr] = (f16)Cacc[vt][nt][r]; }
        __syncthreads();
    }
#undef MROWJ
#undef ML_PREFETCH
}

__device__ __forceinline__ void phase_finish(int li_v) {
    Frame F = make_frame(); const int li = UNI(li_v); const int M = li == DEPTH - 1 ? ML : MT;
    const int gw = F.bid * 8 + F.wave, NGW = F.G * 8;
    const f16* P = WSP(f16, WS_P); const float* HMD = WSP(float, WS_HMD); const float* HL = WSP(float, WS_HL); f16* Y = WSP(f16, WS_Y);
    const float* gn = inp(16) + (size_t)li * BW;
    for (int row = gw; row < M; row += NGW) {
#pragma unroll
        for (int hh = 0; hh < 4; ++hh) { const int c = hh * 256 + 4 * F.lane;
            const f32x4 a = *(const f32x4*)(HMD + (size_t)row * BW + c), bq = *(const f32x4*)(HMD + ((size_t)MT + row) * BW + c);
            const f32x4 s = a + bq; const float ss = wave_sum((s.x * s.x + s.y * s.y) + (s.z * s.z + s.w * s.w));
            const float rstd = rsqrtf(ss * (1.0f / 256.0f) + EPS);
            const f16x4 og = *(const f16x4*)(P + (size_t)row * LDP + PO + c); const f32x4 g = *(const f32x4*)(gn + c);
            u32x2 w; w.x = pk_f16((float)og[0] * s.x * rstd * g.x, (float)og[1] * s.y * rstd * g.y); w.y = pk_f16((float)og[2] * s.z * rstd * g.z, (float)og[3] * s.w * rstd * g.w);
            *(u32x2*)(Y + (size_t)row * BW + c) = w; }
    }
}

constexpr int REP_MIX = 1, REP_L1 = 1, REP_NA = 1, REP_ML = 1; constexpr int REP_GATE = 1, REP_RES = 1, REP_BAR = 0; constexpr int REP_PRO = 1, REP_G1 = 1, REP_G3 = 1, REP_ADALN = 1, REP_LRU0 = 1, REP_FIN = 1;
constexpr int NPL = 13, PH_FINAL = 1 + DEPTH * NPL, NPHASE = PH_FINAL + 1;
__device__ __forceinline__ void ph_gemm_swiglu(int li_v, int which_v) {
    Frame F = make_frame(); const int li = UNI(li_v), which = UNI(which_v);
    unsigned char* wl = F.ws + WS_W + (size_t)li * WL_SIZE; const int M = (which == 1 && li == DEPTH - 1) ? ML : MT;
    pg8::Gemm g{WSP(f16, WS_H), (const f16*)(wl + (which ? WL_W3 : WL_W1)), M, 2 * DFF, D}; pg8::StaticOrder S; S.init(M, 2 * DFF, F.G, F.bid);
    EpiSwiGLU E{WSP(f16, WS_P)}; pg8::gemm_phase<EpiSwiGLU, pg8::StaticOrder, true, true>(F.lds, g, S, E, F.tid);
}
__device__ __forceinline__ void ph_gemm_resid(int li_v, int which_v, float cmul = 1.0f) {
    Frame F = make_frame(); const int li = UNI(li_v), which = UNI(which_v);
    unsigned char* wl = F.ws + WS_W + (size_t)li * WL_SIZE; const int M = (which >= 1 && li == DEPTH - 1) ? ML : MT;
    const float* modl = WSP(float, WS_MOD) + (size_t)li * 5 * NMODC + (2 + 3 * which) * D;
    const f16* A = which == 1 ? WSP(f16, WS_MH) : WSP(f16, WS_P); const f16* Bt = (const f16*)(wl + (which == 0 ? WL_W2 : which == 1 ? WL_WOUT : WL_W4));
    const int K = which == 1 ? D : DFF;
    pg8::Gemm g{A, Bt, M, D, K}; pg8::StaticOrder S; S.init(M, D, F.G, F.bid);
    const bool first = li == 0 && which == 0;
    const float* xl = first ? inp(0) : WSP(float, WS_X); const float* xc = first ? inp(2) - (size_t)ML * D : WSP(float, WS_X);
    EpiResid E{WSP(float, WS_X), modl, (which == 1 ? 1.0f : 0.5f) * cmul, xl, xc}; pg8::gemm_phase<EpiResid, pg8::StaticOrder, true, true>(F.lds, g, S, E, F.tid);
}
__device__ __forceinline__ void ph_gemm_proj(int li_v) {
    Frame F = make_frame(); const int li = UNI(li_v);
    unsigned char* wl = F.ws + WS_W + (size_t)li * WL_SIZE;
    pg8::Gemm g{WSP(f16, WS_H), (const f16*)(wl + WL_WIN), MT, NPIN, D}; pg8::StaticOrder S; S.init(MT, NPIN, F.G, F.bid);
    EpiProj E{WSP(f16, WS_P), WSP(float, WS_G), WSP(float, WS_ROPE)}; pg8::gemm_phase<EpiProj, pg8::StaticOrder, true, true>(F.lds, g, S, E, F.tid);
}
template <int MODE> __device__ __forceinline__ void ph_gemm_gate(int li_v) {
    Frame F = make_frame(); const int li = UNI(li_v);
    unsigned char* wl = F.ws + WS_W + (size_t)li * WL_SIZE; const int M = li == DEPTH - 1 ? ML : MT;
    const f16* Y = WSP(f16, WS_Y) + (size_t)MODE * MT * BW; const f16* wbr = (const f16*)(wl + WL_WBR) + (size_t)MODE * D * BW; const f16* gate = WSP(f16, WS_P) + GX + MODE * D;
    pg8::Gemm g{Y, wbr, M, D, BW}; pg8::StaticOrder S; S.init(M, D, F.G, F.bid);
    EpiGate<MODE> E{gate, WSP(float, WS_MF), WSP(f16, WS_MH)}; pg8::gemm_phase<EpiGate<MODE>, pg8::StaticOrder, true, true>(F.lds, g, S, E, F.tid);
}
__device__ __forceinline__ void phase_lru_p0(int li_v) {
    Frame F = make_frame(); const int li = UNI(li_v);
    if (F.bid * 8 + F.wave < 32) mlstm_gate_scan(F, li, F.bid * 8 + F.wave);
    __syncthreads();
    for (int u = F.bid; u < 4 * 36 * 8; u += F.G) lru_unit<0>(F, li, u);
}
__device__ __forceinline__ void ph_mixers(int li_v) {
    Frame F = make_frame(); const int li = UNI(li_v); const bool last = li == DEPTH - 1;
    for (int rep = 0; rep < REP_ML; ++rep) for (int u = F.bid; u < 256; u += F.G) { mlstm_unit3(F, li, u, !last); __syncthreads(); }
    __syncthreads();
    for (int rep = 0; rep < REP_NA; ++rep) { const int nna = last ? 512 : 576;
      for (int it = F.bid; it < nna; it += F.G) { const bool lat = it < 512; const int x = lat ? it : it - 512;
          const int hp = x & 3, rr = lat ? (x >> 2) & 31 : (x >> 2) & 3, b = lat ? x >> 7 : x >> 4;
          na_tile(F, li, lat, b, rr, F.wave & 3, hp * 2 + (F.wave >> 2)); }
      __syncthreads(); }
    for (int rep = 0; rep < REP_L1; ++rep) { const int nl = last ? 4 * 32 * 8 : 4 * 36 * 8;
      for (int it = F.bid; it < nl; it += F.G) { const int u = last ? (it / 256) * 288 + 32 + (it % 256) : it; lru_unit<1>(F, li, u); } }
}

__global__ void __launch_bounds__(512, 2) mega_fwd(Args args) {
    LAS unsigned char* lds = (LAS unsigned char*)lds_raw;
    const int tid = threadIdx.x;
    volatile LAS unsigned* MISC = (volatile LAS unsigned*)(lds + LDS_MISC);
    if (tid < 64) MISC[tid] = 0u;
    __syncthreads();
    unsigned* barw = (unsigned*)(args.ws + WS_CTL) + 4096;
    XcdBarrier bar; bar.bar = barw; bar.x = 0; bar.st = nullptr;
    const int lo = args.ph_lo, hi = args.ph_hi;
    if (hi - lo > 1) bar = xcd_barrier_post(barw, MISC + 8);
#define IN(k) (lo <= (k) && (k) < hi && ((PHSEL >> ((k) == 0 ? 16 : (k) == PH_FINAL ? 17 : ((k) - 1) % NPL)) & 1))
#define SEAM(k) do { if (lo <= (k) && (k) + 1 < hi) xcd_barrier(bar); } while (0)
    if (IN(0)) for (int rep = 0; rep < REP_PRO; ++rep) { phase_prologue(); __syncthreads(); }
    SEAM(0);
#pragma unroll 1
    for (int li = 0; li < DEPTH; ++li) {
        const int p0 = 1 + li * NPL;
        if (IN(p0 + 0)) for (int rep = 0; rep < REP_ADALN; ++rep) { phase_adaln(li, 0); __syncthreads(); }
        SEAM(p0 + 0); for (int rep = 0; rep < REP_BAR; ++rep) SEAM(p0 + 0);
        if (IN(p0 + 1)) for (int rep = 0; rep < REP_G1; ++rep) { ph_gemm_swiglu(li, 0); __syncthreads(); }
        SEAM(p0 + 1);
        if (IN(p0 + 2)) { ph_gemm_resid(li, 0); for (int rep = 1; rep < REP_RES; ++rep) { __syncthreads(); ph_gemm_resid(li, 0, 0.0f); } }
        SEAM(p0 + 2);
        if (IN(p0 + 3)) phase_adaln(li, 1);
        SEAM(p0 + 3);
        if (IN(p0 + 4)) for (int rep = 0; rep < REP_G3; ++rep) { ph_gemm_proj(li); __syncthreads(); }
        SEAM(p0 + 4);
        if (IN(p0 + 5)) for (int rep = 0; rep < REP_LRU0; ++rep) { phase_lru_p0(li); __syncthreads(); }
        SEAM(p0 + 5);
        if (IN(p0 + 6)) for (int rep = 0; rep < REP_MIX; ++rep) { ph_mixers(li); __syncthreads(); }
        SEAM(p0 + 6);
        if (IN(p0 + 7)) for (int rep = 0; rep < REP_FIN; ++rep) { phase_finish(li); __syncthreads(); }
        SEAM(p0 + 7);
        if (IN(p0 + 8)) for (int rep = 0; rep < REP_GATE; ++rep) { ph_gemm_gate<0>(li); ph_gemm_gate<1>(li); ph_gemm_gate<2>(li); __syncthreads(); }
        SEAM(p0 + 8);
        if (IN(p0 + 9)) ph_gemm_resid(li, 1);
        SEAM(p0 + 9);
        if (IN(p0 + 10)) phase_adaln(li, 2);
        SEAM(p0 + 10);
        if (IN(p0 + 11)) ph_gemm_swiglu(li, 1);
        SEAM(p0 + 11);
        if (IN(p0 + 12)) ph_gemm_resid(li, 2);
        SEAM(p0 + 12);
    }
    if (IN(PH_FINAL)) phase_final();
#undef IN
#undef SEAM
}

extern "C" void kernel_launch(void* const* d_in, const int* in_sizes, int n_in, void* d_out, int out_size, void* d_ws, size_t ws_size, hipStream_t stream) {
    static int grid = 0;
    if (grid == 0) {
        if (n_in != 28 || ws_size < WS_END) { fprintf(stderr, "kernel_launch: unexpected n_in %d or ws_size %zu (< %zu)\n", n_in, ws_size, (size_t)WS_END); grid = -1; return; }
        int dev = 0, cus = 0, per_cu = 0;
        if (hipGetDevice(&dev) != hipSuccess || hipDeviceGetAttribute(&cus, hipDeviceAttributeMultiprocessorCount, dev) != hipSuccess) { grid = -1; return; }
        if (hipFuncSetAttribute((const void*)mega_fwd, hipFuncAttributeMaxDynamicSharedMemorySize, LDS_BYTES) != hipSuccess) { fprintf(stderr, "kernel_launch: hipFuncSetAttribute failed\n"); grid = -1; return; }
        if (hipOccupancyMaxActiveBlocksPerMultiprocessor(&per_cu, (const void*)mega_fwd, 512, LDS_BYTES) != hipSuccess || per_cu < 1) fprintf(stderr, "kernel_launch: occupancy query says %d\n", per_cu);
        (void)hipGetLastError();
        grid = cus;
    }
    if (grid < 0) return;
    (void)hipMemsetAsync((char*)d_ws + WS_CTL, 0, 2 * MiB, stream);
    Args a{};
    for (int i = 0; i < 28; ++i) a.in[i] = (const float*)d_in[i];
    a.out = (float*)d_out; a.ws = (unsigned char*)d_ws;
#if MK_ONE_LAUNCH
    a.ph_lo = 0; a.ph_hi = NPHASE;
    hipLaunchKernelGGL(mega_fwd, dim3(grid), dim3(512), LDS_BYTES, stream, a);
#else
    for (int p = 0; p < NPHASE; ++p) { a.ph_lo = p; a.ph_hi = p + 1; hipLaunchKernelGGL(mega_fwd, dim3(grid), dim3(512), LDS_BYTES, stream, a); }
#endif
}
```

Before: 5.911 ms.

## Split-K context residual GEMMs, persistent LRU blocks, and partition mixer phases across CUs

```diff
diff --git a/kernel.hip b/kernel.hip
--- a/kernel.hip
+++ b/kernel.hip
@@ -139,8 +139,8 @@
 __host__ __device__ __forceinline__ int lds_byte(int r, int c) { const int st = (r >> 4) * 2 + (c >> 5), rr = r & 15, cc = c & 31, ob = rr * 64 + cc * 2; return st * 1024 + (ob ^ (((ob >> 9) & 1) << 5)); }
 __host__ __device__ __forceinline__ void stage_rc(int b, int& R, int& C) { const int st = b / 1024, sb = b % 1024, swz = sb ^ (((sb >> 9) & 1) << 5); R = (st >> 1) * 16 + swz / 64; C = (st & 1) * 32 + (swz % 64) / 2; }
 __host__ __device__ __forceinline__ int perm32(int rho) { const int n = rho >> 4, i = rho & 15; return 8 * (i >> 2) + 4 * n + (i & 3); }
-struct Unit { int pm, pn; };
-struct Gemm { const f16* A; const f16* Bt; int M, N, K; };
+struct Unit { int pm, pn, kp; };
+struct Gemm { const f16* A; const f16* Bt; int M, N, K, ld; };
 struct StaticOrder {
     int nM, nN, nwg, G, c;
     __host__ __device__ void init(int M, int N, int G_, int c_) { nM = M / BM; nN = N / BM; nwg = nM * nN; G = G_; c = c_; }
@@ -148,8 +148,25 @@
         const long L = (long)i * G + c; if (L >= nwg) return false;
         int wgid = (int)L; { const int q = nwg / NXCD, r = nwg % NXCD, xcd = wgid % NXCD, off = wgid / NXCD; wgid = (xcd < r ? xcd * (q + 1) : r * (q + 1) + (xcd - r) * q) + off; }
         const int nig = WGM * nN, gid = wgid / nig, fm = gid * WGM, gsz = (nM - fm) < WGM ? (nM - fm) : WGM;
-        u.pm = fm + ((wgid % nig) % gsz); u.pn = (wgid % nig) / gsz; return true;
-    }
+        u.pm = fm + ((wgid % nig) % gsz); u.pn = (wgid % nig) / gsz; u.kp = 0; return true;
+    }
+    __device__ __forceinline__ void a_ready(const Unit&) const {}
+    __device__ __forceinline__ void done(const Unit&) const {}
+};
+struct ProjLastOrder {
+    int G, c;
+    __device__ bool next(int i, Unit& u) const {
+        const int L = i * G + c; u.kp = 0;
+        if (L < 32 * 61) { const int grp = L / (8 * 61), rem = L % (8 * 61); u.pm = grp * 8 + (rem & 7); u.pn = rem >> 3; return true; }
+        const int x = L - 32 * 61; if (x >= 4 * 21) return false;
+        u.pm = 32 + (x & 3); const int t = x >> 2; u.pn = t < 8 ? 4 + t : (t < 20 ? 20 + (t - 8) : 60); return true;
+    }
+    __device__ __forceinline__ void a_ready(const Unit&) const {}
+    __device__ __forceinline__ void done(const Unit&) const {}
+};
+struct CtxSplitOrder {
+    int c;
+    __device__ bool next(int i, Unit& u) const { if (i > 0 || c >= 128) return false; u.kp = c & 3; const int t = c >> 2; u.pm = 32 + (t >> 3); u.pn = t & 7; return true; }
     __device__ __forceinline__ void a_ready(const Unit&) const {}
     __device__ __forceinline__ void done(const Unit&) const {}
 };
@@ -160,9 +177,9 @@
     unsigned voffA[2], voffB[2];
 #pragma unroll
     for (int i = 0; i < 2; ++i) { int R, C; stage_rc(tid * 16 + i * 8192, R, C); const int Rb = Epi::PERM ? ((R & ~31) + perm32(R & 31)) : R;
-        voffA[i] = (unsigned)(R * K + C) * 2u; voffB[i] = (unsigned)(Rb * K + C) * 2u; }
+        voffA[i] = (unsigned)(R * g.ld + C) * 2u; voffB[i] = (unsigned)(Rb * g.ld + C) * 2u; }
     const size_t kstep = (size_t)(BK * 2);
-    const size_t hstep = (size_t)HALF * K * 2;
+    const size_t hstep = (size_t)HALF * g.ld * 2;
     const size_t tstep = 2 * hstep;
     const unsigned ldsw = (unsigned)wid * 1024u;
     const int aoff = lds_byte(wr * 64 + fr, fq * 8), boff = lds_byte(wc * 32 + fr, fq * 8);
@@ -190,7 +207,7 @@
 #pragma unroll
                 for (int n = 0; n < 2; ++n) acc[a][b][m][n] = (f32x4){0.f, 0.f, 0.f, 0.f};
     f16x8 At[4][2], B0[2][2], B1[2][2];
-    const char* cA = (const char*)g.A + (size_t)cur.pm * tstep; const char* cB = (const char*)g.Bt + (size_t)cur.pn * tstep;
+    const char* cA = (const char*)g.A + (size_t)cur.pm * tstep + (size_t)cur.kp * K * 2; const char* cB = (const char*)g.Bt + (size_t)cur.pn * tstep + (size_t)cur.kp * K * 2;
     S.a_ready(cur);
     if constexpr (SP2) {
         PG8_STAGE(PG8_SB(0, 0), cB, voffB); PG8_STAGE(PG8_SB(0, 1), cB + hstep, voffB); PG8_STAGE(PG8_SA(0, 0), cA, voffA); PG8_STAGE(PG8_SA(0, 1), cA + hstep, voffA);
@@ -207,7 +224,7 @@
     }
     for (;;) {
         const bool has_next = S.next(ui + 1, nxt);
-        const char* nA = has_next ? (const char*)g.A + (size_t)nxt.pm * tstep : cA; const char* nB = has_next ? (const char*)g.Bt + (size_t)nxt.pn * tstep : cB;
+        const char* nA = has_next ? (const char*)g.A + (size_t)nxt.pm * tstep + (size_t)nxt.kp * K * 2 : cA; const char* nB = has_next ? (const char*)g.Bt + (size_t)nxt.pn * tstep + (size_t)nxt.kp * K * 2 : cB;
         for (int t = 0; t < nt; t += 2) {
             const bool last = (t == nt - 2);
             const char* a1 = cA + (size_t)(t + 1) * kstep;
@@ -317,6 +334,28 @@
                     for (int n = 0; n < 2; ++n) { *(f32x4*)(rowp + bj * HALF + n * 16) = *(const f32x4*)(inp_ + bj * HALF + n * 16) + gv[bj][n] * acc[ai][bj][m][n]; } }
     }
 };
+struct EpiResidPart {
+    static constexpr bool PERM = false;
+    float* PART; const float* modg; float coef;
+    __device__ __forceinline__ void operator()(const f32x4 (&acc)[2][2][4][2], const Unit& u, int wr, int wc, int fr, int fq) const {
+        asm volatile("" : "+v"(fr), "+v"(fq));
+        const int row0 = (u.pm - 32) * BM + wr * 64 + fr, col0 = u.pn * BM + wc * 32 + 4 * fq;
+        const float* gp = modg + (size_t)4 * NMODC + col0;
+        f32x4 gv[2][2];
+#pragma unroll
+        for (int bj = 0; bj < 2; ++bj)
+#pragma unroll
+            for (int n = 0; n < 2; ++n) gv[bj][n] = *(const f32x4*)(gp + bj * HALF + n * 16) * coef;
+#pragma unroll
+        for (int ai = 0; ai < 2; ++ai)
+#pragma unroll
+            for (int m = 0; m < 4; ++m) { float* rowp = PART + ((size_t)u.kp * MC + row0 + ai * HALF + m * 16) * D + col0;
+#pragma unroll
+                for (int bj = 0; bj < 2; ++bj)
+#pragma unroll
+                    for (int n = 0; n < 2; ++n) *(f32x4*)(rowp + bj * HALF + n * 16) = gv[bj][n] * acc[ai][bj][m][n]; }
+    }
+};
 struct EpiProj {
     static constexpr bool PERM = true;
     f16* P; float* G; const float* rope;
@@ -463,6 +502,7 @@
     Frame F = make_frame();
     const int gw = F.bid * 8 + F.wave, NGW = F.G * 8;
     const int gt = F.bid * 512 + F.tid, NGT = F.G * 512;
+    { const f32x4* cs = (const f32x4*)inp(2); f32x4* X = WSP(f32x4, WS_X) + (size_t)ML * D / 4; for (int i = gt; i < MC * D / 4; i += NGT) X[i] = cs[i]; }
     { float* rope = WSP(float, WS_ROPE);
       for (int i = gt; i < 4096; i += NGT) { const int pos = i >> 6, j = i & 63; const float inv = powf(10000.0f, -(float)j / 64.0f); const float a = (float)pos * inv; rope[i] = cosf(a); rope[4096 + i] = sinf(a); }
       for (int l = 0; l < DEPTH; ++l) { u32x4* z = (u32x4*)(F.ws + WS_W + (size_t)l * WL_SIZE + WL_WIN + (size_t)15376 * D * 2);
@@ -520,7 +560,7 @@
     const float* gain = inp(6 + which) + (size_t)li * D; const int chunk_shift = 3 * which; const int M = (which == 2 && li == DEPTH - 1) ? ML : MT;
     const int gw = F.bid * 8 + F.wave, NGW = F.G * 8;
     const bool first = li == 0 && which == 0;
-    const float* XL = first ? inp(0) : WSP(float, WS_X); const float* XC = first ? inp(2) - (size_t)ML * D : WSP(float, WS_X); f16* H = WSP(f16, WS_H);
+    const float* XL = first ? inp(0) : WSP(float, WS_X); const float* XC = WSP(float, WS_X); f16* H = WSP(f16, WS_H);
     for (int row = gw; row < M; row += NGW) {
         const float* X = row < ML ? XL : XC;
         const int bidx = row < ML ? row / SEQ : 4;
@@ -528,7 +568,19 @@
         const f32x4* xr = (const f32x4*)(X + (size_t)row * D) + F.lane;
         f32x4 v[8]; float ss = 0.f;
 #pragma unroll
-        for (int j = 0; j < 8; ++j) { v[j] = xr[64 * j]; ss += (v[j].x * v[j].x + v[j].y * v[j].y) + (v[j].z * v[j].z + v[j].w * v[j].w); }
+        for (int j = 0; j < 8; ++j) v[j] = xr[64 * j];
+        if (row >= ML && !first) {
+            const f32x4* pr = (const f32x4*)(WSP(float, WS_HL) + (size_t)(row - ML) * D) + F.lane;
+#pragma unroll
+            for (int kp = 0; kp < 4; ++kp)
+#pragma unroll
+                for (int j = 0; j < 8; ++j) v[j] = v[j] + pr[(size_t)kp * MC * D / 4 + 64 * j];
+            f32x4* xw = (f32x4*)(WSP(float, WS_X) + (size_t)row * D) + F.lane;
+#pragma unroll
+            for (int j = 0; j < 8; ++j) xw[64 * j] = v[j];
+        }
+#pragma unroll
+        for (int j = 0; j < 8; ++j) ss += (v[j].x * v[j].x + v[j].y * v[j].y) + (v[j].z * v[j].z + v[j].w * v[j].w);
         const float rstd = rsqrtf(wave_sum(ss) * (1.0f / D) + EPS);
         u32x2* o = (u32x2*)(H + (size_t)row * D) + F.lane;
 #pragma unroll
@@ -607,90 +659,128 @@
 }
 
 
-template <int PASS> __device__ __forceinline__ void lru_unit(Frame& F, int li, int unit) {
-    const int g = unit & 7, seg = (unit >> 3) % 36, b = unit / 288;
-    const bool isctx = seg < 4; const int row0 = isctx ? ML + b * CTXL + seg * 64 : b * SEQ + (seg - 4) * 64;
-    const int sbeg = isctx ? ML + b * CTXL : b * SEQ, send = sbeg + (isctx ? CTXL : SEQ);
+template <int PASS> __device__ __forceinline__ void lru_block(Frame& F, int li, bool latent_only, int ufirst = 0, int ulimit = 1 << 30) {
     LAS f16* Xc = (LAS f16*)F.lds;
     LAS float* Hs = (LAS float*)(F.lds + 17408);
     const f16* P = WSP(f16, WS_P); float* SUM = WSP(float, WS_LSUM);
-    const int lane = F.lane, wave = F.wave, fr = lane & 15, fq = lane >> 4, tid = F.tid;
-    { const float* cw = inp(18) + (size_t)li * 4 * BW + g * 128; const float* cb = inp(19) + (size_t)li * BW + g * 128;
-#pragma unroll
-      for (int it = 0; it < 2; ++it) { const int id = it * 512 + tid, t = id >> 4, c8 = (id & 15) * 8; const int row = row0 + t;
-          float y[8];
-#pragma unroll
-          for (int e = 0; e < 8; ++e) y[e] = cb[c8 + e];
-#pragma unroll
-          for (int j = 0; j < 4; ++j) { const int rr = row + j - 1; if (rr >= sbeg && rr < send) { const f16x8 xv = *(const f16x8*)(P + (size_t)rr * LDP + LX + g * 128 + c8);
-#pragma unroll
-                  for (int e = 0; e < 8; ++e) y[e] += cw[j * BW + c8 + e] * (float)xv[e]; } }
-          u32x4 w; w.x = pk_f16(y[0], y[1]); w.y = pk_f16(y[2], y[3]); w.z = pk_f16(y[4], y[5]); w.w = pk_f16(y[6], y[7]);
-          *(LAS u32x4*)(Xc + t * 136 + c8) = w; } }
-    __syncthreads();
+    const int lane0 = F.lane, wave = F.wave, tid0 = F.tid; int tid = tid0, c8 = (tid0 & 15) * 8;
+    const int nunits = min(latent_only ? 4 * 32 * 8 : 4 * 36 * 8, ulimit);
+#define LRU_UNIT(it) (latent_only ? ((it) / 256) * 288 + 32 + ((it) % 256) : (it))
+#define LRU_ROW0(u) ((((u) >> 3) % 36) < 4 ? ML + ((u) / 288) * CTXL + (((u) >> 3) % 36) * 64 : ((u) / 288) * SEQ + ((((u) >> 3) % 36) - 4) * 64)
+#define LRU_SBEG(u) ((((u) >> 3) % 36) < 4 ? ML + ((u) / 288) * CTXL : ((u) / 288) * SEQ)
+#define LRU_SEND(u) (LRU_SBEG(u) + ((((u) >> 3) % 36) < 4 ? CTXL : SEQ))
+    f16x8 raw[2][4];
+#define LRU_PREFETCH(u) do { const int row0_ = LRU_ROW0(u), sb_ = LRU_SBEG(u), se_ = LRU_SEND(u), g_ = (u) & 7; \
+        _Pragma("unroll") for (int it_ = 0; it_ < 2; ++it_) { const int row_ = row0_ + ((it_ * 512 + tid) >> 4); \
+            _Pragma("unroll") for (int j_ = 0; j_ < 4; ++j_) { const int rr_ = row_ + j_ - 1; raw[it_][j_] = (f16x8){0, 0, 0, 0, 0, 0, 0, 0}; \
+                if (rr_ >= sb_ && rr_ < se_) raw[it_][j_] = *(const f16x8*)(P + (size_t)rr_ * LDP + LX + g_ * 128 + c8); } } } while (0)
+    int gprev = -1;
+    f16x8 wa[2][4], wx[2][4]; float bav[2], bxv[2], sp[2];
+    if (ufirst + F.bid < nunits) LRU_PREFETCH(LRU_UNIT(ufirst + F.bid));
 #pragma unroll 1
-    for (int q = 0; q < 2; ++q) {
-        const int c = wave * 2 + q, n = c >> 3, jt = c & 7, ch = g * 128 + 16 * jt + fr;
-        const f16* wt = WSP(f16, WS_WLRU) + ((((size_t)li * 2 + 0) * 2 + n) * 8 + g) * 128 * 128 + (size_t)(16 * jt + fr) * 128 + 8 * fq;
-        f16x8 wa[4], wx[4];
-#pragma unroll
-        for (int ks = 0; ks < 4; ++ks) { wa[ks] = *(const f16x8*)(wt + 32 * ks); wx[ks] = *(const f16x8*)(wt + (size_t)2 * 8 * 128 * 128 + 32 * ks); }
-        const float bav = inp(21)[(size_t)li * 2 * BW + n * BW + ch], bxv = inp(23)[(size_t)li * 2 * BW + n * BW + ch];
-        const float sp = log1pf(expf(-inp(24)[(size_t)li * 2 * BW + n * BW + ch]));
-        float carry = 0.f, aprod = 1.f;
+    for (int itu = ufirst + F.bid; itu < nunits; itu += F.G) {
+        const int unit = LRU_UNIT(itu);
+        int lane = lane0; tid = tid0; asm volatile("" : "+v"(lane), "+v"(tid));
+        const int fr = lane & 15, fq = lane >> 4; c8 = (tid & 15) * 8;
+        const int g = unit & 7, seg = (unit >> 3) % 36, b = unit / 288;
+        const bool isctx = seg < 4; const int row0 = LRU_ROW0(unit);
+        if (g != gprev) {
+            gprev = g;
+#pragma unroll
+            for (int q = 0; q < 2; ++q) { const int c = wave * 2 + q, n = c >> 3, jt = c & 7, ch = g * 128 + 16 * jt + fr;
+                const f16* wt = WSP(f16, WS_WLRU) + ((((size_t)li * 2 + 0) * 2 + n) * 8 + g) * 128 * 128 + (size_t)(16 * jt + fr) * 128 + 8 * fq;
+#pragma unroll
+                for (int ks = 0; ks < 4; ++ks) { wa[q][ks] = *(const f16x8*)(wt + 32 * ks); wx[q][ks] = *(const f16x8*)(wt + (size_t)2 * 8 * 128 * 128 + 32 * ks); }
+                bav[q] = inp(21)[(size_t)li * 2 * BW + n * BW + ch]; bxv[q] = inp(23)[(size_t)li * 2 * BW + n * BW + ch];
+                sp[q] = log1pf(expf(-inp(24)[(size_t)li * 2 * BW + n * BW + ch])); }
+        }
+        const float* cw = inp(18) + (size_t)li * 4 * BW + g * 128 + c8; const float* cb = inp(19) + (size_t)li * BW + g * 128 + c8;
+#pragma unroll
+        for (int it = 0; it < 2; ++it) { const int t = (it * 512 + tid) >> 4;
+            float y[8];
+#pragma unroll
+            for (int e = 0; e < 8; ++e) { y[e] = cb[e];
+#pragma unroll
+                for (int j = 0; j < 4; ++j) y[e] += cw[j * BW + e] * (float)raw[it][j][e]; }
+            u32x4 w; w.x = pk_f16(y[0], y[1]); w.y = pk_f16(y[2], y[3]); w.z = pk_f16(y[4], y[5]); w.w = pk_f16(y[6], y[7]);
+            *(LAS u32x4*)(Xc + t * 136 + c8) = w; }
+        __syncthreads();
+        if (itu + F.G < nunits) LRU_PREFETCH(LRU_UNIT(itu + F.G));
+#pragma unroll
+        for (int q = 0; q < 2; ++q) {
+            const int c = wave * 2 + q, n = c >> 3, jt = c & 7, ch = g * 128 + 16 * jt + fr;
+            float carry = 0.f, aprod = 1.f;
+            if (PASS == 1) {
+                const float* sb = SUM + ((size_t)b * 36 * 2 + n) * 2048 + ch * 2;
+                const int cnt = n == 0 ? seg : (isctx ? 3 - seg : 39 - seg);
+                f32x2 pv[9];
+#pragma unroll
+                for (int e = 0; e < 9; ++e) { const int p = fq * 9 + e; const int s2 = n == 0 ? p : (isctx ? 3 - p : (p < 4 ? 3 - p : 39 - p));
+                    pv[e] = (f32x2){1.f, 0.f}; if (p < cnt) pv[e] = *(const f32x2*)(sb + (size_t)s2 * 4096); }
+                float Al = 1.f, Ul = 0.f;
+#pragma unroll
+                for (int e = 0; e < 9; ++e) { Ul = Ul * pv[e].x + pv[e].y; Al *= pv[e].x; }
+#pragma unroll
+                for (int gg = 0; gg < 4; ++gg) { const float Ag = __shfl(Al, gg * 16 + fr), Ug = __shfl(Ul, gg * 16 + fr); carry = carry * Ag + Ug; }
+                __builtin_amdgcn_sched_barrier(0);
+            }
+            float av_[4][4], uv_[4][4];
+#pragma unroll
+            for (int tt = 0; tt < 4; ++tt) {
+                f32x4 racc = (f32x4){0.f, 0.f, 0.f, 0.f}, iacc = (f32x4){0.f, 0.f, 0.f, 0.f};
+#pragma unroll
+                for (int ks = 0; ks < 4; ++ks) { const f16x8 a = *(const LAS f16x8*)(Xc + (16 * tt + fr) * 136 + 32 * ks + 8 * fq); racc = mfma16(a, wa[q][ks], racc); iacc = mfma16(a, wx[q][ks], iacc); }
+#pragma unroll
+                for (int r = 0; r < 4; ++r) { const int t = 16 * tt + 4 * fq + r; const float rg = sigmoidf_(racc[r] + bav[q]), ig = sigmoidf_(iacc[r] + bxv[q]);
+                    const float log_a = -8.0f * rg * sp[q]; av_[tt][r] = __expf(log_a);
+                    const float y2 = 2.0f * log_a;
+                    const float om = y2 > -0.125f ? -y2 * (1.0f + y2 * (0.5f + y2 * (0.16666667f + y2 * (0.041666668f + y2 * 0.0083333338f)))) : 1.0f - __expf(y2);
+                    uv_[tt][r] = __builtin_amdgcn_sqrtf(om) * ig * (float)Xc[t * 136 + 16 * jt + fr]; }
+                if (tt & 1) __builtin_amdgcn_sched_barrier(0);
+            }
+#pragma unroll
+            for (int k = 0; k < 4; ++k) {
+                const int tt = n ? 3 - k : k;
+                float a4[4], u4[4];
+#pragma unroll
+                for (int r = 0; r < 4; ++r) { a4[r] = n ? av_[3 - k][r] : av_[k][r]; u4[r] = n ? uv_[3 - k][r] : uv_[k][r]; }
+                float Al = 1.f, Ul = 0.f;
+#pragma unroll
+                for (int rr = 0; rr < 4; ++rr) { const float ar = n ? a4[3 - rr] : a4[rr], ur = n ? u4[3 - rr] : u4[rr]; Ul = Ul * ar + ur; Al *= ar; }
+                float preA = 1.f, preU = 0.f, totA = 1.f, totU = 0.f;
+#pragma unroll
+                for (int gg = 0; gg < 4; ++gg) { const int gsrc = n ? 3 - gg : gg; const float Ag = __shfl(Al, gsrc * 16 + fr), Ug = __shfl(Ul, gsrc * 16 + fr);
+                    const bool before = n ? (gsrc > fq) : (gsrc < fq);
+                    if (before) { preU = preU * Ag + Ug; preA *= Ag; }
+                    totU = totU * Ag + Ug; totA *= Ag; }
+                float hrun = carry * preA + preU;
+#pragma unroll
+                for (int rr = 0; rr < 4; ++rr) { const float ar = n ? a4[3 - rr] : a4[rr], ur = n ? u4[3 - rr] : u4[rr]; hrun = ar * hrun + ur;
+                    if (PASS == 1) Hs[(n * 64 + 16 * tt + 4 * fq + (n ? 3 - rr : rr)) * 128 + 16 * jt + fr] = hrun; }
+                carry = carry * totA + totU; aprod *= totA;
+            }
+            if (PASS == 0 && fq == 0) { f32x2 v = {aprod, carry}; *(f32x2*)(SUM + (((size_t)b * 36 + seg) * 2 + n) * 2048 + ch * 2) = v; }
+            __builtin_amdgcn_sched_barrier(0);
+        }
+        __syncthreads();
         if (PASS == 1) {
-            const float* sb = SUM + ((size_t)b * 36 * 2 + n) * 2048 + ch * 2;
-            const int cnt = n == 0 ? seg : (isctx ? 3 - seg : 39 - seg);
-            f32x2 pv[9];
-#pragma unroll
-            for (int e = 0; e < 9; ++e) { const int p = fq * 9 + e; const int s2 = n == 0 ? p : (isctx ? 3 - p : (p < 4 ? 3 - p : 39 - p));
-                pv[e] = (f32x2){1.f, 0.f}; if (p < cnt) pv[e] = *(const f32x2*)(sb + (size_t)s2 * 4096); }
-            float Al = 1.f, Ul = 0.f;
-#pragma unroll
-            for (int e = 0; e < 9; ++e) { Ul = Ul * pv[e].x + pv[e].y; Al *= pv[e].x; }
-#pragma unroll
-            for (int gg = 0; gg < 4; ++gg) { const float Ag = __shfl(Al, gg * 16 + fr), Ug = __shfl(Ul, gg * 16 + fr); carry = carry * Ag + Ug; }
-        }
-#pragma unroll 1
-        for (int k = 0; k < 4; ++k) {
-            const int tt = n ? 3 - k : k;
-            f32x4 racc = (f32x4){0.f, 0.f, 0.f, 0.f}, iacc = (f32x4){0.f, 0.f, 0.f, 0.f};
-#pragma unroll
-            for (int ks = 0; ks < 4; ++ks) { const f16x8 a = *(const LAS f16x8*)(Xc + (16 * tt + fr) * 136 + 32 * ks + 8 * fq); racc = mfma16(a, wa[ks], racc); iacc = mfma16(a, wx[ks], iacc); }
-            float av_[4], uv_[4];
-#pragma unroll
-            for (int r = 0; r < 4; ++r) { const int t = 16 * tt + 4 * fq + r; const float rg = sigmoidf_(racc[r] + bav), ig = sigmoidf_(iacc[r] + bxv);
-                const float log_a = -8.0f * rg * sp; av_[r] = expf(log_a); uv_[r] = sqrtf(-expm1f(2.0f * log_a)) * ig * (float)Xc[t * 136 + 16 * jt + fr]; }
-            float Al = 1.f, Ul = 0.f;
-#pragma unroll
-            for (int rr = 0; rr < 4; ++rr) { const int r = n ? 3 - rr : rr; Ul = Ul * av_[r] + uv_[r]; Al *= av_[r]; }
-            float preA = 1.f, preU = 0.f, totA = 1.f, totU = 0.f;
-#pragma unroll
-            for (int gg = 0; gg < 4; ++gg) { const int gsrc = n ? 3 - gg : gg; const float Ag = __shfl(Al, gsrc * 16 + fr), Ug = __shfl(Ul, gsrc * 16 + fr);
-                const bool before = n ? (gsrc > fq) : (gsrc < fq);
-                if (before) { preU = preU * Ag + Ug; preA *= Ag; }
-                totU = totU * Ag + Ug; totA *= Ag; }
-            float hrun = carry * preA + preU;
-#pragma unroll
-            for (int rr = 0; rr < 4; ++rr) { const int r = n ? 3 - rr : rr; hrun = av_[r] * hrun + uv_[r];
-                if (PASS == 1) Hs[(n * 64 + 16 * tt + 4 * fq + r) * 128 + 16 * jt + fr] = hrun; }
-            carry = carry * totA + totU; aprod *= totA;
-        }
-        if (PASS == 0 && fq == 0) { f32x2 v = {aprod, carry}; *(f32x2*)(SUM + (((size_t)b * 36 + seg) * 2 + n) * 2048 + ch * 2) = v; }
-    }
-    __syncthreads();
-    if (PASS == 1) {
-        f16* Y = WSP(f16, WS_Y) + (size_t)2 * MT * BW;
-#pragma unroll
-        for (int it = 0; it < 2; ++it) { const int id = it * 512 + tid, t = id >> 4, c8 = (id & 15) * 8; const int row = row0 + t;
-            const f16x8 gg = *(const f16x8*)(P + (size_t)row * LDP + LG + g * 128 + c8);
-            float y[8];
-#pragma unroll
-            for (int e = 0; e < 8; ++e) y[e] = (Hs[t * 128 + c8 + e] + Hs[(64 + t) * 128 + c8 + e]) * (float)gg[e];
-            u32x4 w; w.x = pk_f16(y[0], y[1]); w.y = pk_f16(y[2], y[3]); w.z = pk_f16(y[4], y[5]); w.w = pk_f16(y[6], y[7]);
-            *(u32x4*)(Y + (size_t)row * BW + g * 128 + c8) = w; }
-        __syncthreads();
-    }
+            f16* Y = WSP(f16, WS_Y) + (size_t)2 * MT * BW;
+#pragma unroll
+            for (int it = 0; it < 2; ++it) { const int t = (it * 512 + tid) >> 4; const int row = row0 + t;
+                const f16x8 gg = *(const f16x8*)(P + (size_t)row * LDP + LG + g * 128 + c8);
+                float y[8];
+#pragma unroll
+                for (int e = 0; e < 8; ++e) y[e] = (Hs[t * 128 + c8 + e] + Hs[(64 + t) * 128 + c8 + e]) * (float)gg[e];
+                u32x4 w; w.x = pk_f16(y[0], y[1]); w.y = pk_f16(y[2], y[3]); w.z = pk_f16(y[4], y[5]); w.w = pk_f16(y[6], y[7]);
+                *(u32x4*)(Y + (size_t)row * BW + g * 128 + c8) = w; }
+            __syncthreads();
+        }
+    }
+#undef LRU_UNIT
+#undef LRU_ROW0
+#undef LRU_SBEG
+#undef LRU_SEND
+#undef LRU_PREFETCH
 }
 
 __device__ __forceinline__ void na_unit(Frame& F, int li, int unit) {
@@ -828,6 +918,90 @@
 #pragma unroll
       for (int c = 0; c < 4; ++c) { const u32x4 w = *(const LAS u32x4*)(Ot + row * 136 + seg * 32 + c * 8);
           *(u32x4*)(Y + (size_t)(q0row + row) * BW + h * 128 + seg * 32 + c * 8) = w; } }
+}
+
+
+__device__ __forceinline__ void na_item(Frame& F, int li, bool lat, int b, int rr, int hpair) {
+    constexpr int KB = 34816, VB = 36864, BUF = KB + VB;
+    const int lane = F.lane, wave = F.wave, fr = lane & 15, fq = lane >> 4, tid = F.tid;
+    const int i = wave & 3, hs = wave >> 2, h = hpair * 2 + hs;
+    const f16* P = WSP(f16, WS_P); f16* Y = WSP(f16, WS_Y) + (size_t)1 * MT * BW;
+    const float* rpb = inp(17) + ((size_t)li * 8 + h) * 15 * 31;
+    const int q0row = lat ? b * SEQ + rr * 64 + 16 * i : ML + b * CTXL + rr * 64 + 16 * i;
+    f16x8 qf[4];
+#pragma unroll
+    for (int ks = 0; ks < 4; ++ks) qf[ks] = *(const f16x8*)(P + (size_t)(q0row + fr) * LDP + NQ + h * 128 + 32 * ks + 8 * fq);
+    f32x4 oacc[8];
+#pragma unroll
+    for (int dt = 0; dt < 8; ++dt) oacc[dt] = (f32x4){0.f, 0.f, 0.f, 0.f};
+    float m_run = -INFINITY, l_run = 0.f;
+    const int c0 = min(max(16 * i - 8, 0), 32), rs = min(max(rr - 4, 0), 24), qc = 16 * i + fr, cs = min(max(qc - 8, 0), 48);
+    const int nstep = lat ? 12 : 4, nwin = lat ? 8 : 0;
+#define NA_ROWBASE(st) ((st) < nwin ? b * SEQ + (rs + (st)) * 64 : ML + b * CTXL + ((st) - nwin) * 64)
+    f16x8 pre[8];
+#define NA_LOAD(st) do { const int rb_ = NA_ROWBASE(st); _Pragma("unroll") for (int it_ = 0; it_ < 8; ++it_) { const int id_ = it_ * 512 + tid, rem_ = id_ & 2047; \
+        pre[it_] = *(const f16x8*)(P + (size_t)(rb_ + ((rem_ >> 4) & 63)) * LDP + ((id_ >> 11) ? NV : NK) + (hpair * 2 + (rem_ >> 10)) * 128 + (rem_ & 15) * 8); } } while (0)
+#define NA_STORE(buf) do { _Pragma("unroll") for (int it_ = 0; it_ < 8; ++it_) { const int id_ = it_ * 512 + tid, rem_ = id_ & 2047, hs_ = rem_ >> 10, key_ = (rem_ >> 4) & 63, ch_ = rem_ & 15; \
+        LAS f16* d_ = (LAS f16*)(F.lds + (buf) * BUF + ((id_ >> 11) ? KB + (hs_ * 64 + key_) * 288 : (hs_ * 64 + key_) * 272)) + ch_ * 8; *(LAS f16x8*)d_ = pre[it_]; } } while (0)
+    NA_LOAD(0); NA_STORE(0);
+    __syncthreads();
+#pragma unroll 1
+    for (int st = 0; st < nstep; ++st) {
+        const int cur = st & 1;
+        if (st + 1 < nstep) NA_LOAD(st + 1);
+        const bool win = st < nwin;
+        const LAS f16* Kb = (const LAS f16*)(F.lds + cur * BUF) + hs * 64 * 136;
+        const LAS f16* Vb = (const LAS f16*)(F.lds + cur * BUF + KB) + hs * 64 * 144;
+        const int nsub = win ? 1 : 2;
+#pragma unroll 1
+        for (int sub = 0; sub < nsub; ++sub) {
+            const int koff = win ? c0 : 32 * sub;
+            f32x4 sacc[2];
+#pragma unroll
+            for (int nt = 0; nt < 2; ++nt) { sacc[nt] = (f32x4){0.f, 0.f, 0.f, 0.f};
+#pragma unroll
+                for (int ks = 0; ks < 4; ++ks) { const f16x8 kf = *(const LAS f16x8*)(Kb + (koff + 16 * nt + fr) * 136 + 32 * ks + 8 * fq); sacc[nt] = mfma16(kf, qf[ks], sacc[nt]); } }
+            float sv[8]; float bm = -INFINITY;
+#pragma unroll
+            for (int nt = 0; nt < 2; ++nt)
+#pragma unroll
+                for (int r = 0; r < 4; ++r) { float x = sacc[nt][r];
+                    if (win) { const int kc = c0 + 16 * nt + 4 * fq + r; const bool valid = kc >= cs && kc < cs + 16; const int dc = min(max(kc - qc + 15, 0), 30);
+                        const float bias = rpb[(rs + st - rr + 7) * 31 + dc]; x = valid ? x + bias : -INFINITY; }
+                    sv[nt * 4 + r] = x; bm = fmaxf(bm, x); }
+            bm = fmaxf(bm, __shfl_xor(bm, 16)); bm = fmaxf(bm, __shfl_xor(bm, 32));
+            const float m_new = fmaxf(m_run, bm), alpha = __expf(m_run - m_new);
+            float ps = 0.f;
+#pragma unroll
+            for (int e = 0; e < 8; ++e) { sv[e] = __expf(sv[e] - m_new); ps += sv[e]; }
+            ps += __shfl_xor(ps, 16); ps += __shfl_xor(ps, 32);
+            l_run = l_run * alpha + ps; m_run = m_new;
+            f16x8 pf;
+#pragma unroll
+            for (int e = 0; e < 8; ++e) pf[e] = (f16)sv[e];
+            const LAS f16* vb = Vb + (koff + 4 * fq + (fr >> 2)) * 144 + 4 * (fr & 3);
+#pragma unroll
+            for (int dt = 0; dt < 8; ++dt) { oacc[dt] = oacc[dt] * alpha;
+                const f16x4 alo = lds_tr4(vb + 16 * dt), ahi = lds_tr4(vb + 16 * 144 + 16 * dt);
+                const f16x8 a = __builtin_shufflevector(alo, ahi, 0, 1, 2, 3, 4, 5, 6, 7);
+                oacc[dt] = mfma16(a, pf, oacc[dt]); }
+        }
+        if (st + 1 < nstep) NA_STORE(cur ^ 1);
+        __syncthreads();
+    }
+#undef NA_ROWBASE
+#undef NA_LOAD
+#undef NA_STORE
+    const float inv = 1.0f / l_run;
+    LAS f16* Ot = (LAS f16*)(F.lds + wave * 4352);
+#pragma unroll
+    for (int dt = 0; dt < 8; ++dt) { u32x2 w; w.x = pk_f16(oacc[dt][0] * inv, oacc[dt][1] * inv); w.y = pk_f16(oacc[dt][2] * inv, oacc[dt][3] * inv);
+        *(LAS u32x2*)(Ot + fr * 136 + 16 * dt + 4 * fq) = w; }
+    { const int row = lane >> 2, seg = lane & 3;
+#pragma unroll
+      for (int c = 0; c < 4; ++c) { const u32x4 w = *(const LAS u32x4*)(Ot + row * 136 + seg * 32 + c * 8);
+          *(u32x4*)(Y + (size_t)(q0row + row) * BW + h * 128 + seg * 32 + c * 8) = w; } }
+    __syncthreads();
 }
 
 __device__ __forceinline__ void mlstm_unit(Frame& F, int li, int unit, bool ctx_out) {
@@ -1149,6 +1323,115 @@
 #undef ML_PREFETCH
 }
 
+__device__ __forceinline__ void mlstm_unit5(Frame& F, int li, int unit, bool ctx_out) {
+    const int vs = unit & 3, dir = (unit >> 2) & 1, h = (unit >> 3) & 3, b = unit >> 5, seq = unit >> 2;
+    constexpr int QS = 0, KS = 33792, VS = 67584, SC = 78848, C16 = 88064, VEC = 130304, NVT = 5, VP = 88;
+    LAS f16* Qs = (LAS f16*)(F.lds + QS); LAS f16* Ks = (LAS f16*)(F.lds + KS); LAS f16* Vs = (LAS f16*)(F.lds + VS);
+    LAS f16* Sc = (LAS f16*)(F.lds + SC); LAS f16* Cs = (LAS f16*)(F.lds + C16);
+    LAS float* gv = (LAS float*)(F.lds + VEC);
+    LAS float* av = gv; LAS float* Rv = gv + 64; LAS float* interv = gv + 128; LAS float* eneg = gv + 192; LAS f16* w16 = (LAS f16*)(gv + 320); LAS float* misc = gv + 352;
+    const f16* P = WSP(f16, WS_P); float* HMD = WSP(float, WS_HMD) + (size_t)dir * MT * BW;
+    const float* GS = WSP(float, WS_GS) + (size_t)seq * 36 * 320; const float* GD = WSP(float, WS_GS + 3 * 512 * 1024) + seq * 36;
+    const int lane = F.lane, wave = F.wave, fr = lane & 15, fq = lane >> 4, tid = F.tid;
+    for (int i = tid; i < 80 * 264; i += 512) Cs[i] = (f16)0.f;
+    for (int i = tid; i < 64 * 16; i += 512) Vs[(i >> 4) * VP + 64 + (i & 15)] = ((i & 15) == 0) ? (f16)1.f : (f16)0.f;
+    f32x4 Cacc[NVT][2];
+#pragma unroll
+    for (int vt = 0; vt < NVT; ++vt)
+#pragma unroll
+        for (int nt = 0; nt < 2; ++nt) Cacc[vt][nt] = (f32x4){0.f, 0.f, 0.f, 0.f};
+#define MROWJ(j, s) (((j) < 4 ? ML + b * CTXL : b * SEQ) + (dir ? ((j) < 4 ? CTXL : SEQ) - 1 - (((j) < 4 ? (j) * 64 : ((j) - 4) * 64) + (s)) : ((j) < 4 ? (j) * 64 : ((j) - 4) * 64) + (s)))
+    f16x8 qreg[4], kreg[4], vreg; float greg = 0.f, dreg = 0.f;
+#define ML_PREFETCH(j) do { \
+        _Pragma("unroll") for (int it = 0; it < 4; ++it) { const int i_ = it * 512 + tid, s_ = i_ >> 5, c8_ = i_ & 31; const size_t ro_ = (size_t)MROWJ(j, s_) * LDP + h * 256 + c8_ * 8; \
+            qreg[it] = *(const f16x8*)(P + ro_ + PQ); kreg[it] = *(const f16x8*)(P + ro_ + PK); } \
+        vreg = *(const f16x8*)(P + (size_t)MROWJ(j, tid >> 3) * LDP + PV + h * 256 + vs * 64 + (tid & 7) * 8); \
+        if (tid < 320) greg = GS[(j) * 320 + tid]; \
+        if (tid == 320) dreg = GD[j]; } while (0)
+    ML_PREFETCH(0);
+    __syncthreads();
+#pragma unroll 1
+    for (int j = 0; j < 36; ++j) {
+        const bool isctx = j < 4;
+#pragma unroll
+        for (int it = 0; it < 4; ++it) { const int i = it * 512 + tid, s = i >> 5, c8 = i & 31;
+            *(LAS f16x8*)(Qs + s * 264 + c8 * 8) = qreg[it]; *(LAS f16x8*)(Ks + s * 264 + c8 * 8) = kreg[it]; }
+        *(LAS f16x8*)(Vs + (tid >> 3) * VP + (tid & 7) * 8) = vreg;
+        if (tid < 320) { gv[tid] = greg; if (tid >= 256) w16[tid - 256] = (f16)greg; }
+        if (tid == 320) misc[0] = dreg;
+        __syncthreads();
+        if (j + 1 < 36) ML_PREFETCH(j + 1);
+        const bool need_out = !isctx || ctx_out;
+        f32x4 nacc[NVT];
+        if (need_out) {
+            if (wave >= 4) {
+                const int i = wave - 4; f32x4 sacc[4];
+#pragma unroll
+                for (int st = 0; st < 4; ++st) sacc[st] = (f32x4){0.f, 0.f, 0.f, 0.f};
+#pragma unroll
+                for (int ks = 0; ks < 8; ++ks) { const f16x8 a = *(const LAS f16x8*)(Qs + (16 * i + fr) * 264 + 32 * ks + 8 * fq);
+#pragma unroll
+                    for (int st = 0; st < 4; ++st) if (st <= i) { const f16x8 bq = *(const LAS f16x8*)(Ks + (16 * st + fr) * 264 + 32 * ks + 8 * fq); sacc[st] = mfma16(a, bq, sacc[st]); } }
+#pragma unroll
+                for (int st = 0; st < 4; ++st) { const int sidx = 16 * st + fr; const float as = av[sidx];
+#pragma unroll
+                    for (int r = 0; r < 4; ++r) { const int t = 16 * i + 4 * fq + r; const float val = (st <= i && sidx <= t) ? sacc[st][r] * __expf(as - Rv[t]) : 0.f; Sc[t * 72 + sidx] = (f16)val; } }
+            } else {
+                const int i = wave;
+#pragma unroll
+                for (int vt = 0; vt < NVT; ++vt) nacc[vt] = (f32x4){0.f, 0.f, 0.f, 0.f};
+#pragma unroll
+                for (int ks = 0; ks < 8; ++ks) { const f16x8 a = *(const LAS f16x8*)(Qs + (16 * i + fr) * 264 + 32 * ks + 8 * fq);
+#pragma unroll
+                    for (int vt = 0; vt < NVT; ++vt) { const f16x8 bc = *(const LAS f16x8*)(Cs + (16 * vt + fr) * 264 + 32 * ks + 8 * fq); nacc[vt] = mfma16(a, bc, nacc[vt]); } }
+#pragma unroll
+                for (int r = 0; r < 4; ++r) { const float sc_ = interv[16 * i + 4 * fq + r];
+#pragma unroll
+                    for (int vt = 0; vt < NVT; ++vt) nacc[vt][r] *= sc_; }
+            }
+        }
+        __syncthreads();
+        f16x8 vf[2][NVT];
+#pragma unroll
+        for (int k2 = 0; k2 < 2; ++k2)
+#pragma unroll
+            for (int vt = 0; vt < NVT; ++vt) { const LAS f16* p = Vs + (32 * k2 + 8 * fq + (fr >> 2)) * VP + 16 * vt + 4 * (fr & 3);
+                const f16x4 lo = lds_tr4(p), hi = lds_tr4(p + 4 * VP); vf[k2][vt] = __builtin_shufflevector(lo, hi, 0, 1, 2, 3, 4, 5, 6, 7); }
+        if (need_out && wave < 4) {
+            const int i = wave;
+#pragma unroll
+            for (int k2 = 0; k2 < 2; ++k2) { const f16x8 a = *(const LAS f16x8*)(Sc + (16 * i + fr) * 72 + 32 * k2 + 8 * fq);
+#pragma unroll
+                for (int vt = 0; vt < NVT; ++vt) nacc[vt] = mfma16(a, vf[k2][vt], nacc[vt]); }
+#pragma unroll
+            for (int r = 0; r < 4; ++r) { const int t = 16 * i + 4 * fq + r; const float dn = __shfl(nacc[4][r], lane & 48); const float inv = 1.0f / fmaxf(fabsf(dn), eneg[t]);
+                float* hp = HMD + (size_t)MROWJ(j, t) * BW + h * 256 + vs * 64 + fr;
+                hp[0] = nacc[0][r] * inv; hp[16] = nacc[1][r] * inv; hp[32] = nacc[2][r] * inv; hp[48] = nacc[3][r] * inv; }
+        }
+        { const float decay = misc[0];
+#pragma unroll
+          for (int vt = 0; vt < NVT; ++vt)
+#pragma unroll
+              for (int nt = 0; nt < 2; ++nt) Cacc[vt][nt] = Cacc[vt][nt] * decay;
+#pragma unroll
+          for (int k2 = 0; k2 < 2; ++k2) { const f16x8 wf = *(const LAS f16x8*)(w16 + 32 * k2 + 8 * fq);
+#pragma unroll
+              for (int nt = 0; nt < 2; ++nt) { const LAS f16* p = Ks + (32 * k2 + 8 * fq + (fr >> 2)) * 264 + 32 * wave + 16 * nt + 4 * (fr & 3);
+                  const f16x4 lo = lds_tr4(p), hi = lds_tr4(p + 4 * 264); const f16x8 bk = __builtin_shufflevector(lo, hi, 0, 1, 2, 3, 4, 5, 6, 7);
+#pragma unroll
+                  for (int vt = 0; vt < NVT; ++vt) Cacc[vt][nt] = mfma16(vf[k2][vt] * wf, bk, Cacc[vt][nt]); } }
+#pragma unroll
+          for (int vt = 0; vt < NVT; ++vt)
+#pragma unroll
+              for (int nt = 0; nt < 2; ++nt)
+#pragma unroll
+                  for (int r = 0; r < 4; ++r) Cs[(16 * vt + 4 * fq + r) * 264 + 32 * wave + 16 * nt + fr] = (f16)Cacc[vt][nt][r]; }
+        __syncthreads();
+    }
+#undef MROWJ
+#undef ML_PREFETCH
+}
+
 __device__ __forceinline__ void phase_finish(int li_v) {
     Frame F = make_frame(); const int li = UNI(li_v); const int M = li == DEPTH - 1 ? ML : MT;
     const int gw = F.bid * 8 + F.wave, NGW = F.G * 8;
@@ -1171,51 +1454,77 @@
 __device__ __forceinline__ void ph_gemm_swiglu(int li_v, int which_v) {
     Frame F = make_frame(); const int li = UNI(li_v), which = UNI(which_v);
     unsigned char* wl = F.ws + WS_W + (size_t)li * WL_SIZE; const int M = (which == 1 && li == DEPTH - 1) ? ML : MT;
-    pg8::Gemm g{WSP(f16, WS_H), (const f16*)(wl + (which ? WL_W3 : WL_W1)), M, 2 * DFF, D}; pg8::StaticOrder S; S.init(M, 2 * DFF, F.G, F.bid);
+    pg8::Gemm g{WSP(f16, WS_H), (const f16*)(wl + (which ? WL_W3 : WL_W1)), M, 2 * DFF, D, D}; pg8::StaticOrder S; S.init(M, 2 * DFF, F.G, F.bid);
     EpiSwiGLU E{WSP(f16, WS_P)}; pg8::gemm_phase<EpiSwiGLU, pg8::StaticOrder, true, true>(F.lds, g, S, E, F.tid);
 }
 __device__ __forceinline__ void ph_gemm_resid(int li_v, int which_v, float cmul = 1.0f) {
     Frame F = make_frame(); const int li = UNI(li_v), which = UNI(which_v);
-    unsigned char* wl = F.ws + WS_W + (size_t)li * WL_SIZE; const int M = (which >= 1 && li == DEPTH - 1) ? ML : MT;
+    unsigned char* wl = F.ws + WS_W + (size_t)li * WL_SIZE;
     const float* modl = WSP(float, WS_MOD) + (size_t)li * 5 * NMODC + (2 + 3 * which) * D;
     const f16* A = which == 1 ? WSP(f16, WS_MH) : WSP(f16, WS_P); const f16* Bt = (const f16*)(wl + (which == 0 ? WL_W2 : which == 1 ? WL_WOUT : WL_W4));
     const int K = which == 1 ? D : DFF;
-    pg8::Gemm g{A, Bt, M, D, K}; pg8::StaticOrder S; S.init(M, D, F.G, F.bid);
+    pg8::Gemm g{A, Bt, ML, D, K, K}; pg8::StaticOrder S; S.init(ML, D, F.G, F.bid);
     const bool first = li == 0 && which == 0;
-    const float* xl = first ? inp(0) : WSP(float, WS_X); const float* xc = first ? inp(2) - (size_t)ML * D : WSP(float, WS_X);
-    EpiResid E{WSP(float, WS_X), modl, (which == 1 ? 1.0f : 0.5f) * cmul, xl, xc}; pg8::gemm_phase<EpiResid, pg8::StaticOrder, true, true>(F.lds, g, S, E, F.tid);
+    const float* xl = first ? inp(0) : WSP(float, WS_X);
+    EpiResid E{WSP(float, WS_X), modl, (which == 1 ? 1.0f : 0.5f) * cmul, xl, xl}; pg8::gemm_phase<EpiResid, pg8::StaticOrder, true, true>(F.lds, g, S, E, F.tid);
+}
+__device__ __forceinline__ void ph_gemm_resid_ctx(int li_v, int which_v) {
+    Frame F = make_frame(); const int li = UNI(li_v), which = UNI(which_v);
+    if (which >= 1 && li == DEPTH - 1) return;
+    unsigned char* wl = F.ws + WS_W + (size_t)li * WL_SIZE;
+    const float* modl = WSP(float, WS_MOD) + (size_t)li * 5 * NMODC + (2 + 3 * which) * D;
+    const f16* A = which == 1 ? WSP(f16, WS_MH) : WSP(f16, WS_P); const f16* Bt = (const f16*)(wl + (which == 0 ? WL_W2 : which == 1 ? WL_WOUT : WL_W4));
+    const int K = which == 1 ? D : DFF;
+    pg8::Gemm g{A, Bt, MT, D, K / 4, K}; pg8::CtxSplitOrder S{F.bid};
+    EpiResidPart E{WSP(float, WS_HL), modl, which == 1 ? 1.0f : 0.5f}; pg8::gemm_phase<EpiResidPart, pg8::CtxSplitOrder, false, true>(F.lds, g, S, E, F.tid);
 }
 __device__ __forceinline__ void ph_gemm_proj(int li_v) {
     Frame F = make_frame(); const int li = UNI(li_v);
     unsigned char* wl = F.ws + WS_W + (size_t)li * WL_SIZE;
-    pg8::Gemm g{WSP(f16, WS_H), (const f16*)(wl + WL_WIN), MT, NPIN, D}; pg8::StaticOrder S; S.init(MT, NPIN, F.G, F.bid);
-    EpiProj E{WSP(f16, WS_P), WSP(float, WS_G), WSP(float, WS_ROPE)}; pg8::gemm_phase<EpiProj, pg8::StaticOrder, true, true>(F.lds, g, S, E, F.tid);
+    pg8::Gemm g{WSP(f16, WS_H), (const f16*)(wl + WL_WIN), MT, NPIN, D, D};
+    EpiProj E{WSP(f16, WS_P), WSP(float, WS_G), WSP(float, WS_ROPE)};
+    if (li == DEPTH - 1) { pg8::ProjLastOrder S{F.G, F.bid}; pg8::gemm_phase<EpiProj, pg8::ProjLastOrder, true, true>(F.lds, g, S, E, F.tid); }
+    else { pg8::StaticOrder S; S.init(MT, NPIN, F.G, F.bid); pg8::gemm_phase<EpiProj, pg8::StaticOrder, true, true>(F.lds, g, S, E, F.tid); }
 }
 template <int MODE> __device__ __forceinline__ void ph_gemm_gate(int li_v) {
     Frame F = make_frame(); const int li = UNI(li_v);
     unsigned char* wl = F.ws + WS_W + (size_t)li * WL_SIZE; const int M = li == DEPTH - 1 ? ML : MT;
     const f16* Y = WSP(f16, WS_Y) + (size_t)MODE * MT * BW; const f16* wbr = (const f16*)(wl + WL_WBR) + (size_t)MODE * D * BW; const f16* gate = WSP(f16, WS_P) + GX + MODE * D;
-    pg8::Gemm g{Y, wbr, M, D, BW}; pg8::StaticOrder S; S.init(M, D, F.G, F.bid);
+    pg8::Gemm g{Y, wbr, M, D, BW, BW}; pg8::StaticOrder S; S.init(M, D, F.G, F.bid);
     EpiGate<MODE> E{gate, WSP(float, WS_MF), WSP(f16, WS_MH)}; pg8::gemm_phase<EpiGate<MODE>, pg8::StaticOrder, true, true>(F.lds, g, S, E, F.tid);
 }
 __device__ __forceinline__ void phase_lru_p0(int li_v) {
     Frame F = make_frame(); const int li = UNI(li_v);
-    if (F.bid * 8 + F.wave < 32) mlstm_gate_scan(F, li, F.bid * 8 + F.wave);
-    __syncthreads();
-    for (int u = F.bid; u < 4 * 36 * 8; u += F.G) lru_unit<0>(F, li, u);
-}
-__device__ __forceinline__ void ph_mixers(int li_v) {
-    Frame F = make_frame(); const int li = UNI(li_v); const bool last = li == DEPTH - 1;
-    for (int rep = 0; rep < REP_ML; ++rep) for (int u = F.bid; u < 256; u += F.G) { mlstm_unit3(F, li, u, !last); __syncthreads(); }
-    __syncthreads();
+    if (F.G >= 64) {
+        if (F.bid < 4) mlstm_gate_scan(F, li, F.bid * 8 + F.wave);
+        else if (F.bid >= 8) { F.bid -= 8; F.G -= 8; lru_block<0>(F, li, false); }
+    } else { if (F.bid * 8 + F.wave < 32) mlstm_gate_scan(F, li, F.bid * 8 + F.wave); __syncthreads(); lru_block<0>(F, li, false); }
+}
+#ifndef MIXSEL
+#define MIXSEL 7
+#endif
+__device__ __forceinline__ void ph_mix_mlstm(int li_v) {
+    Frame F = make_frame(); const int li = UNI(li_v); const bool last = li == DEPTH - 1; const int half = F.G >> 1;
+    if (F.bid >= half) return;
+    for (int rep = 0; rep < REP_ML; ++rep) for (int u = F.bid; u < 128; u += half) { mlstm_unit5(F, li, u, !last); __syncthreads(); }
+}
+__device__ __forceinline__ void ph_mix_na(int li_v) {
+    Frame F = make_frame(); const int li = UNI(li_v); const bool last = li == DEPTH - 1; const int half = F.G >> 1;
+    if (F.bid < half) return;
+    F.bid -= half; F.G -= half;
     for (int rep = 0; rep < REP_NA; ++rep) { const int nna = last ? 512 : 576;
       for (int it = F.bid; it < nna; it += F.G) { const bool lat = it < 512; const int x = lat ? it : it - 512;
           const int hp = x & 3, rr = lat ? (x >> 2) & 31 : (x >> 2) & 3, b = lat ? x >> 7 : x >> 4;
-          na_tile(F, li, lat, b, rr, F.wave & 3, hp * 2 + (F.wave >> 2)); }
+          na_item(F, li, lat, b, rr, hp); }
       __syncthreads(); }
-    for (int rep = 0; rep < REP_L1; ++rep) { const int nl = last ? 4 * 32 * 8 : 4 * 36 * 8;
-      for (int it = F.bid; it < nl; it += F.G) { const int u = last ? (it / 256) * 288 + 32 + (it % 256) : it; lru_unit<1>(F, li, u); } }
-}
+}
+__device__ __forceinline__ void ph_mix_lru(int li_v) {
+    Frame F = make_frame(); const int li = UNI(li_v); const bool last = li == DEPTH - 1; const int half = F.G >> 1;
+    const int total = last ? 4 * 32 * 8 : 4 * 36 * 8, nu = (total * 45 / 64) & ~7;
+    if (F.bid < half) { F.G = half; for (int rep = 0; rep < REP_L1; ++rep) lru_block<1>(F, li, last, nu, total); }
+    else { F.bid -= half; F.G -= half; for (int rep = 0; rep < REP_L1; ++rep) lru_block<1>(F, li, last, 0, nu); }
+}
+__device__ __forceinline__ void ph_mixers(int li_v) { ph_mix_mlstm(li_v); __syncthreads(); ph_mix_na(li_v); __syncthreads(); ph_mix_lru(li_v); }
 
 __global__ void __launch_bounds__(512, 2) mega_fwd(Args args) {
     LAS unsigned char* lds = (LAS unsigned char*)lds_raw;
@@ -1238,7 +1547,7 @@
         SEAM(p0 + 0); for (int rep = 0; rep < REP_BAR; ++rep) SEAM(p0 + 0);
         if (IN(p0 + 1)) for (int rep = 0; rep < REP_G1; ++rep) { ph_gemm_swiglu(li, 0); __syncthreads(); }
         SEAM(p0 + 1);
-        if (IN(p0 + 2)) { ph_gemm_resid(li, 0); for (int rep = 1; rep < REP_RES; ++rep) { __syncthreads(); ph_gemm_resid(li, 0, 0.0f); } }
+        if (IN(p0 + 2)) { ph_gemm_resid(li, 0); ph_gemm_resid_ctx(li, 0); }
         SEAM(p0 + 2);
         if (IN(p0 + 3)) phase_adaln(li, 1);
         SEAM(p0 + 3);
@@ -1252,13 +1561,13 @@
         SEAM(p0 + 7);
         if (IN(p0 + 8)) for (int rep = 0; rep < REP_GATE; ++rep) { ph_gemm_gate<0>(li); ph_gemm_gate<1>(li); ph_gemm_gate<2>(li); __syncthreads(); }
         SEAM(p0 + 8);
-        if (IN(p0 + 9)) ph_gemm_resid(li, 1);
+        if (IN(p0 + 9)) { ph_gemm_resid(li, 1); ph_gemm_resid_ctx(li, 1); }
         SEAM(p0 + 9);
         if (IN(p0 + 10)) phase_adaln(li, 2);
         SEAM(p0 + 10);
         if (IN(p0 + 11)) ph_gemm_swiglu(li, 1);
         SEAM(p0 + 11);
-        if (IN(p0 + 12)) ph_gemm_resid(li, 2);
+        if (IN(p0 + 12)) { ph_gemm_resid(li, 2); ph_gemm_resid_ctx(li, 2); }
         SEAM(p0 + 12);
     }
     if (IN(PH_FINAL)) phase_final();
```

New measurement: 5.349 ms. -9.5%, faster.
